# Optimization experiments

Measured on AMD Instinct MI355X. Metric: run time of the kernel, lower is better.

Reference implementation:

```python
"""Hybrid bidirectional encoder trunk: parallel HGRN2 (bidirectional gated linear recurrence with state expansion) and FNet (2-D DFT per channel group) branches on one shared pre-normalised input, merged by per-channel sigmoid gates, then one output projection and a residual add; final RMSNorm.

Inputs:  x_prompt (BATCH, SEQ, D_MODEL), x_sample (DEC_BATCH, DEC_SEQ, D_MODEL), weights stacked over DEPTH.
Outputs: (y_prompt (BATCH, SEQ, D_MODEL), y_sample (DEC_BATCH, DEC_SEQ, D_MODEL)).
"""
import jax, jax.numpy as jnp
from jax import lax

D_MODEL = 4096
BATCH = 2
SEQ = 8192
DEPTH = 1
DEC_BATCH = 8
DEC_SEQ = 2048

HG_HEADS = 32
HG_DK = D_MODEL // HG_HEADS
HG_DV = D_MODEL // HG_HEADS
D_A = HG_HEADS * HG_DV
CHUNK = 64
FN_GROUPS = 4
D_B = D_MODEL // 2
FN_CG = D_B // FN_GROUPS
N_IN = 5 * D_A + 2 * D_B + 2 * D_MODEL
EPS = 1e-6


def _rmsnorm(x, g):
    xf = x.astype(jnp.float32)
    y = xf * lax.rsqrt(jnp.mean(xf * xf, axis=-1, keepdims=True) + EPS)
    return (y * g.astype(jnp.float32)).astype(x.dtype)


def _gla_chunkwise(q, k, v, log_f):
    """S_t = diag(f_t) S_{t-1} + k_t v_t^T ; o_t = S_t^T q_t, chunkwise.
    q, k, log_f: (B, L, H, DK); v: (B, L, H, DV) -> o (B, L, H, DV) float32."""
    B, L, H, DK = q.shape
    DV = v.shape[-1]
    n = L // CHUNK

    def to_chunks(t):
        return t.astype(jnp.float32).reshape(B, n, CHUNK, H, t.shape[-1]).transpose(1, 0, 3, 2, 4)

    qc, kc, vc, gc = to_chunks(q), to_chunks(k), to_chunks(v), to_chunks(log_f)
    tri = jnp.tril(jnp.ones((CHUNK, CHUNK), dtype=bool))[None, None, :, :, None]

    def step(S, inp):
        qi, ki, vi, gi = inp
        b = jnp.cumsum(gi, axis=2)
        diff = b[:, :, :, None, :] - b[:, :, None, :, :]
        decay = jnp.exp(jnp.where(tri, diff, -jnp.inf))
        scores = jnp.einsum('bhtk,bhsk,bhtsk->bhts', qi, ki, decay)
        o = (jnp.einsum('bhts,bhsv->bhtv', scores, vi)
             + jnp.einsum('bhtk,bhkv->bhtv', qi * jnp.exp(b), S))
        b_last = b[:, :, -1:, :]
        S_new = (jnp.exp(b_last[:, :, 0, :])[..., None] * S
                 + jnp.einsum('bhsk,bhsv->bhkv', ki * jnp.exp(b_last - b), vi))
        return S_new, o

    S0 = jnp.zeros((B, H, DK, DV), jnp.float32)
    _, oc = lax.scan(step, S0, (qc, kc, vc, gc))
    return oc.transpose(1, 0, 3, 2, 4).reshape(B, L, H, DV)


def _forget(zf, lb):
    """f = lb + (1-lb) sigmoid(z); returns (log f, 1 - f) in float32."""
    zf = zf.astype(jnp.float32)
    f = lb + (1.0 - lb) * jax.nn.sigmoid(zf)
    return jnp.log(f), (1.0 - lb) * jax.nn.sigmoid(-zf)


def _layer(x, g_norm, w_in, lb_fwd, lb_bwd, g_head, w_a, w_b, w_o):
    B, L, _ = x.shape
    h = _rmsnorm(x, g_norm)
    z = h @ w_in
    splits = [D_A, 2 * D_A, 3 * D_A, 4 * D_A, 5 * D_A,
              5 * D_A + D_B, 5 * D_A + 2 * D_B, 5 * D_A + 2 * D_B + D_MODEL]
    q, zf_f, zf_b, i_v, gate_a, u_b, gate_b, m_a, m_b = jnp.split(z, splits, axis=-1)

    heads = lambda t: t.reshape(B, L, HG_HEADS, -1)
    qh = heads(jax.nn.silu(q.astype(jnp.float32)) * (HG_DK ** -0.5))
    vh = heads(i_v.astype(jnp.float32))
    logf_f, k_f = _forget(zf_f, lb_fwd)
    logf_b, k_b = _forget(zf_b, lb_bwd)
    o_f = _gla_chunkwise(qh, heads(k_f), vh, heads(logf_f))
    rev = lambda t: jnp.flip(t, axis=1)
    o_b = rev(_gla_chunkwise(rev(qh), rev(heads(k_b)), rev(vh), rev(heads(logf_b))))
    o = o_f + o_b
    o = o * lax.rsqrt(jnp.mean(o * o, axis=-1, keepdims=True) + EPS) * g_head.astype(jnp.float32)
    a_out = o.reshape(B, L, D_A).astype(x.dtype) * jax.nn.silu(gate_a)
    p_a = a_out @ w_a

    u = u_b.astype(jnp.float32).reshape(B, L, FN_GROUPS, FN_CG)
    fu = jnp.fft.fft2(u, axes=(1, 3), norm="ortho").real.reshape(B, L, D_B)
    b_out = fu.astype(x.dtype) * jax.nn.silu(gate_b)
    p_b = b_out @ w_b

    m = jax.nn.sigmoid(m_a) * p_a + jax.nn.sigmoid(m_b) * p_b
    return x + m @ w_o


def _trunk(x, norm_gain, w_in, lbs_fwd, lbs_bwd, head_norm_gain, w_branch_a, w_branch_b, w_out, final_norm_gain):
    for l in range(DEPTH):
        x = _layer(x, norm_gain[l], w_in[l], lbs_fwd[l], lbs_bwd[l], head_norm_gain[l],
                   w_branch_a[l], w_branch_b[l], w_out[l])
    return _rmsnorm(x, final_norm_gain)


def setup_inputs(seed: int = 0) -> dict:
    key = jax.random.key(seed)
    ks = jax.random.split(key, 12)
    f32 = jnp.float32
    return {
        "x_prompt": jax.random.normal(ks[0], (BATCH, SEQ, D_MODEL), f32),
        "x_sample": jax.random.normal(ks[1], (DEC_BATCH, DEC_SEQ, D_MODEL), f32),
        "norm_gain": 1.0 + 0.02 * jax.random.normal(ks[2], (DEPTH, D_MODEL), f32),
        "w_in": jax.random.normal(ks[3], (DEPTH, D_MODEL, N_IN), f32) * D_MODEL ** -0.5,
        "lower_bounds_fwd": 0.1 * jax.random.normal(ks[4], (DEPTH + 1, D_A), f32),
        "lower_bounds_bwd": 0.1 * jax.random.normal(ks[5], (DEPTH + 1, D_A), f32),
        "head_norm_gain": 1.0 + 0.02 * jax.random.normal(ks[6], (DEPTH, HG_HEADS, HG_DV), f32),
        "w_branch_a": jax.random.normal(ks[7], (DEPTH, D_A, D_MODEL), f32) * D_A ** -0.5,
        "w_branch_b": jax.random.normal(ks[8], (DEPTH, D_B, D_MODEL), f32) * D_B ** -0.5,
        "w_out": jax.random.normal(ks[9], (DEPTH, D_MODEL, D_MODEL), f32) * D_MODEL ** -0.5,
        "final_norm_gain": 1.0 + 0.02 * jax.random.normal(ks[10], (D_MODEL,), f32),
    }


def reference(x_prompt, x_sample, norm_gain, w_in, lower_bounds_fwd, lower_bounds_bwd,
              head_norm_gain, w_branch_a, w_branch_b, w_out, final_norm_gain):
    lbs_fwd = jnp.cumsum(jax.nn.softmax(lower_bounds_fwd.astype(jnp.float32), axis=0), axis=0)
    lbs_bwd = jnp.cumsum(jax.nn.softmax(lower_bounds_bwd.astype(jnp.float32), axis=0), axis=0)
    y_prompt = _trunk(x_prompt, norm_gain, w_in, lbs_fwd, lbs_bwd, head_norm_gain,
                      w_branch_a, w_branch_b, w_out, final_norm_gain)
    y_sample = _trunk(x_sample, norm_gain, w_in, lbs_fwd, lbs_bwd, head_norm_gain,
                      w_branch_a, w_branch_b, w_out, final_norm_gain)
    return (y_prompt, y_sample)
```

## Files before the change

### kernel.hip

```cpp
#include <hip/hip_runtime.h>
#include <cstdio>
#include <cstdint>

#define LAS __attribute__((address_space(3)))
#define GAS __attribute__((address_space(1)))
typedef unsigned short bf16_t;
typedef short bf16x8 __attribute__((ext_vector_type(8)));
typedef short bf16x4 __attribute__((ext_vector_type(4)));
typedef float f32x2 __attribute__((ext_vector_type(2)));
typedef float f32x4 __attribute__((ext_vector_type(4)));
typedef float f32x16 __attribute__((ext_vector_type(16)));
typedef unsigned u32x2 __attribute__((ext_vector_type(2)));
typedef unsigned u32x4 __attribute__((ext_vector_type(4)));

#ifndef MK_N_LAUNCHES
#define MK_N_LAUNCHES 1
#endif
#ifndef GLA_NAIVE
#define GLA_NAIVE 0
#endif

constexpr int D = 4096, TOK = 32768, NPT = 16384, LP = 8192, LSQ = 2048, NH = 32, DH = 128, DB = 2048, CG = 512;
constexpr int C_U = 20480, C_MA = 24576, C_MB = 28672;
constexpr float EPS = 1e-6f;
constexpr int N_PHASES = 10;

constexpr size_t MiB = 1u << 20;
constexpr size_t WS_CTL = 0, CTL_ZERO_BYTES = 1 * MiB;
constexpr size_t WS_LBF = 1 * MiB, WS_LBB = 1 * MiB + 16384;
constexpr size_t WS_WIN = 2 * MiB, WS_WA = 258 * MiB, WS_WB = 290 * MiB, WS_WO = 306 * MiB, WS_H = 338 * MiB;
constexpr size_t WS_Q = 594 * MiB, WS_KF = 850 * MiB, WS_KB = 1106 * MiB, WS_V = 1362 * MiB, WS_GA = 1618 * MiB;
constexpr size_t WS_DFTC = 1874 * MiB, WS_DFTS2 = 1876 * MiB, WS_BOUT = 1892 * MiB, WS_END = 2020 * MiB;
constexpr size_t WS_PA = WS_Q, WS_U = WS_KF, WS_SGB = WS_KF + 128 * MiB, WS_M = WS_KF, WS_ABT = WS_KB, WS_DFTS8 = WS_V, WS_PB = WS_GA;
constexpr size_t ABT_SAMPLE_OFF = (size_t)2 * 2048 * 16384;
constexpr int CW_TMO = 0, CW_BAR = 4096;

constexpr int RING_BYTES = 131072;
constexpr int LDSCTL_OFF = RING_BYTES, MISC_OFF = LDSCTL_OFF + 320;
constexpr int LDS_BYTES = 147456;
constexpr int NWAVES = 8;

typedef __bf16 bf16x2_t __attribute__((ext_vector_type(2)));
__device__ __forceinline__ unsigned cvt_pk_bf16(float lo, float hi) { f32x2 v = {lo, hi}; bf16x2_t b = __builtin_convertvector(v, bf16x2_t); return __builtin_bit_cast(unsigned, b); }
__device__ __forceinline__ float bf_lo(unsigned w) { return __uint_as_float(w << 16); }
__device__ __forceinline__ float bf_hi(unsigned w) { return __uint_as_float(w & 0xffff0000u); }
__device__ __forceinline__ float fexp(float x) { return __builtin_amdgcn_exp2f(x * 1.44269504089f); }
__device__ __forceinline__ float frcp(float x) { return __builtin_amdgcn_rcpf(x); }
__device__ __forceinline__ float fsig(float x) { return frcp(1.f + fexp(-x)); }
__device__ __forceinline__ float fsilu(float x) { return x * fsig(x); }
__device__ __forceinline__ float flog(float x) { return __builtin_amdgcn_logf(x) * 0.69314718056f; }
__device__ __forceinline__ float wave_sum(float v) {
#pragma unroll
    for (int o = 1; o < 64; o <<= 1) v += __shfl_xor(v, o);
    return v;
}
#define LDS_WAIT() asm volatile("s_waitcnt lgkmcnt(0)" ::: "memory")
#define VM_WAIT() asm volatile("s_waitcnt vmcnt(0)" ::: "memory")

namespace pg8 {
constexpr int BM = 256, BK = 64, HALF = 128, HTB = HALF * BK * 2, STAGE_BYTES = 8 * HTB, NXCD = 8, WGM = 8;
__host__ __device__ __forceinline__ int lds_byte(int r, int c) { const int st = (r >> 4) * 2 + (c >> 5), rr = r & 15, cc = c & 31, ob = rr * 64 + cc * 2; return st * 1024 + (ob ^ (((ob >> 9) & 1) << 5)); }
__host__ __device__ __forceinline__ void stage_rc(int b, int& R, int& C) { const int st = b / 1024, sb = b % 1024, swz = sb ^ (((sb >> 9) & 1) << 5); R = (st >> 1) * 16 + swz / 64; C = (st & 1) * 32 + (swz % 64) / 2; }
__host__ __device__ __forceinline__ int perm32(int rho) { const int n = rho >> 4, i = rho & 15; return 8 * (i >> 2) + 4 * n + (i & 3); }

struct Unit { int pm, pn; };
struct Ptrs { const char* a0; const char* a1; const char* b0; const char* b1; };

struct StaticOrder {
    int nM, nN, nwg, G, c;
    __host__ __device__ void init(int M, int N, int G_, int c_) { nM = M / BM; nN = N / BM; nwg = nM * nN; G = G_; c = c_; }
    __host__ __device__ bool next(int i, Unit& u) const {
        const long L = (long)i * G + c; if (L >= nwg) return false;
        int wgid = (int)L; { const int q = nwg / NXCD, r = nwg % NXCD, xcd = wgid % NXCD, off = wgid / NXCD; wgid = (xcd < r ? xcd * (q + 1) : r * (q + 1) + (xcd - r) * q) + off; }
        const int nig = WGM * nN, gid = wgid / nig, fm = gid * WGM, gsz = (nM - fm) < WGM ? (nM - fm) : WGM;
        u.pm = fm + ((wgid % nig) % gsz); u.pn = (wgid % nig) / gsz; return true;
    }
};

template <class P>
__device__ __forceinline__ void gemm_phase(LAS unsigned char* lds, const P& p) {
    const int tid = threadIdx.x, wid = __builtin_amdgcn_readfirstlane(tid >> 6), lane = tid & 63, wr = wid >> 2, wc = wid & 3, fr = lane & 15, fq = lane >> 4;
    const int nt = p.nt;
    unsigned voffA[2], voffB[2];
#pragma unroll
    for (int i = 0; i < 2; ++i) { int R, C; stage_rc(tid * 16 + i * 8192, R, C); const int Rb = P::PERM ? ((R & ~31) + perm32(R & 31)) : R;
        voffA[i] = (unsigned)(R * p.lda + C) * 2u; voffB[i] = (unsigned)(Rb * p.ldb + C) * 2u; }
    const size_t kstep = (size_t)(BK * 2);
    const unsigned ldsw = (unsigned)wid * 1024u;
    const int aoff = lds_byte(wr * 64 + fr, fq * 8), boff = lds_byte(wc * 32 + fr, fq * 8);
#define PG8_SA(b, h) (((b) * 2 + (h)) * HTB)
#define PG8_SB(b, h) ((4 + (b) * 2 + (h)) * HTB)
#define PG8_STAGE(bufoff, gbase, voff) do { _Pragma("unroll") for (int _i = 0; _i < 2; ++_i) \
        __builtin_amdgcn_global_load_lds((const unsigned*)((const char*)(gbase) + (voff)[_i]), (LAS unsigned*)(lds + (bufoff) + ldsw + _i * 8192), 16, 0, 0); } while (0)
#define PG8_LDA(dst, b, h) do { _Pragma("unroll") for (int m = 0; m < 4; ++m) _Pragma("unroll") for (int k = 0; k < 2; ++k) dst[m][k] = *(const LAS bf16x8*)(lds + PG8_SA(b, h) + aoff + m * 2048 + k * 1024); } while (0)
#define PG8_LDB(dst, b, h) do { _Pragma("unroll") for (int n = 0; n < 2; ++n) _Pragma("unroll") for (int k = 0; k < 2; ++k) dst[n][k] = *(const LAS bf16x8*)(lds + PG8_SB(b, h) + boff + n * 2048 + k * 1024); } while (0)
#define PG8_MMA(ai, bj, At, Bt) do { __builtin_amdgcn_s_setprio(1); _Pragma("unroll") for (int m = 0; m < 4; ++m) _Pragma("unroll") for (int n = 0; n < 2; ++n) _Pragma("unroll") for (int k = 0; k < 2; ++k) \
        acc[ai][bj][m][n] = __builtin_amdgcn_mfma_f32_16x16x32_bf16(Bt[n][k], At[m][k], acc[ai][bj][m][n], 0, 0, 0); __builtin_amdgcn_s_setprio(0); } while (0)
#define PG8_WAIT_V(n) asm volatile("s_waitcnt vmcnt(" #n ")" ::: "memory")
#define PG8_WAIT_L(n) asm volatile("s_waitcnt lgkmcnt(" #n ")" ::: "memory")
#define PG8_BAR __builtin_amdgcn_s_barrier()
#define PG8_SCHED __builtin_amdgcn_sched_barrier(0)
    Unit cur, nxt; int ui = 0;
    if (!p.next(0, cur)) return;
    f32x4 acc[2][2][4][2];
#pragma unroll
    for (int a = 0; a < 2; ++a)
#pragma unroll
        for (int b = 0; b < 2; ++b)
#pragma unroll
            for (int m = 0; m < 4; ++m)
#pragma unroll
                for (int n = 0; n < 2; ++n) acc[a][b][m][n] = (f32x4){0.f, 0.f, 0.f, 0.f};
    bf16x8 At[4][2], B0[2][2], B1[2][2];
    Ptrs cq; p.ptrs(cur, cq);
    PG8_STAGE(PG8_SB(0, 0), cq.b0, voffB); PG8_STAGE(PG8_SB(0, 1), cq.b1, voffB); PG8_STAGE(PG8_SA(0, 0), cq.a0, voffA); PG8_STAGE(PG8_SA(0, 1), cq.a1, voffA);
    if (wr == 1) PG8_BAR;
    PG8_WAIT_V(2); PG8_BAR;
    PG8_STAGE(PG8_SB(1, 0), cq.b0 + kstep, voffB); PG8_STAGE(PG8_SA(1, 0), cq.a0 + kstep, voffA); PG8_STAGE(PG8_SB(1, 1), cq.b1 + kstep, voffB);
    PG8_WAIT_V(6); PG8_BAR;
    for (;;) {
        const bool has_next = p.next(ui + 1, nxt);
        Ptrs nq = cq; if (has_next) p.ptrs(nxt, nq);
        for (int t = 0; t < nt; t += 2) {
            const bool last = (t == nt - 2);
            const size_t o1 = (size_t)(t + 1) * kstep, o2 = (size_t)(t + 2) * kstep;
            const char* a1_1 = cq.a1 + o1;
            const char* a2_0 = last ? nq.a0 : cq.a0 + o2; const char* a2_1 = last ? nq.a1 : cq.a1 + o2;
            const char* b2_0 = last ? nq.b0 : cq.b0 + o2; const char* b2_1 = last ? nq.b1 : cq.b1 + o2;
            PG8_LDB(B0, 0, 0); PG8_LDB(B1, 0, 1); PG8_SCHED; PG8_LDA(At, 0, 0); PG8_STAGE(PG8_SA(1, 1), a1_1, voffA);
            PG8_WAIT_V(8); PG8_WAIT_L(0); PG8_BAR; PG8_MMA(0, 0, At, B0); PG8_MMA(0, 1, At, B1); PG8_BAR; PG8_SCHED;
            PG8_LDA(At, 0, 1); PG8_STAGE(PG8_SB(0, 0), b2_0, voffB); PG8_STAGE(PG8_SB(0, 1), b2_1, voffB); PG8_STAGE(PG8_SA(0, 0), a2_0, voffA);
            PG8_WAIT_V(8); PG8_WAIT_L(0); PG8_BAR; PG8_MMA(1, 0, At, B0); PG8_MMA(1, 1, At, B1); PG8_BAR; PG8_SCHED;
            PG8_LDB(B0, 1, 0); PG8_LDB(B1, 1, 1); PG8_SCHED; PG8_LDA(At, 1, 0); PG8_STAGE(PG8_SA(0, 1), a2_1, voffA);
            PG8_WAIT_V(8); PG8_WAIT_L(0); PG8_BAR; PG8_MMA(0, 0, At, B0); PG8_MMA(0, 1, At, B1); PG8_BAR; PG8_SCHED;
            PG8_LDA(At, 1, 1); PG8_STAGE(PG8_SB(1, 0), b2_0 + kstep, voffB); PG8_STAGE(PG8_SB(1, 1), b2_1 + kstep, voffB); PG8_STAGE(PG8_SA(1, 0), a2_0 + kstep, voffA);
            PG8_WAIT_V(8); PG8_WAIT_L(0); PG8_BAR; PG8_MMA(1, 0, At, B0); PG8_MMA(1, 1, At, B1); PG8_BAR; PG8_SCHED;
        }
        if (wr == 0) PG8_BAR;
        p.epi(acc, cur, wr, wc, fr, fq);
        if (!has_next) break;
#pragma unroll
        for (int a = 0; a < 2; ++a)
#pragma unroll
            for (int b = 0; b < 2; ++b)
#pragma unroll
                for (int m = 0; m < 4; ++m)
#pragma unroll
                    for (int n = 0; n < 2; ++n) acc[a][b][m][n] = (f32x4){0.f, 0.f, 0.f, 0.f};
        cur = nxt; cq = nq; ++ui;
        if (wr == 1) PG8_BAR;
    }
    PG8_WAIT_V(0);
    PG8_BAR;
#undef PG8_SA
#undef PG8_SB
#undef PG8_STAGE
#undef PG8_LDA
#undef PG8_LDB
#undef PG8_MMA
#undef PG8_WAIT_V
#undef PG8_WAIT_L
#undef PG8_BAR
#undef PG8_SCHED
}
}

#define XB_TMO      128
#define XB_XCNT(j)  (256  + 64 * (j))
#define XB_XSUB(j)  (1280 + 64 * (j))
#define XB_XGEN(j)  (2304 + 64 * (j))
#define XB_TOP      3328
#define XB_TOPGEN   3392
#define XCD_BAR_WORDS 3456
#define XB_SPIN_CAP (1u << 18)
__device__ __forceinline__ unsigned xb_ld(unsigned* p)              { return __hip_atomic_load(p, __ATOMIC_RELAXED, __HIP_MEMORY_SCOPE_AGENT); }
__device__ __forceinline__ unsigned xb_add(unsigned* p, unsigned v) { return __hip_atomic_fetch_add(p, v, __ATOMIC_RELAXED, __HIP_MEMORY_SCOPE_AGENT); }
__device__ __forceinline__ unsigned xb_xcc_id() { return (unsigned)__builtin_amdgcn_s_getreg((3 << 11) | 20) & 0xFu; }
#define XB_SPIN(cond, bar) do { unsigned _sp = 0; while (cond) { __builtin_amdgcn_s_sleep(1); \
    if ((++_sp & 255u) == 0u) { if (xb_ld(&(bar)[XB_TMO])) break; if (_sp > XB_SPIN_CAP) { atomicAdd(&(bar)[XB_TMO], 1u); break; } } } } while (0)
struct XcdBarrier { unsigned* bar; unsigned x; volatile LAS unsigned* st; };
__device__ __forceinline__ XcdBarrier xcd_barrier_post(unsigned* bar, volatile LAS unsigned* st) {
    XcdBarrier b; b.bar = bar; b.x = xb_xcc_id(); b.st = st;
    if (threadIdx.x == 0) (void)xb_add(&bar[XB_XCNT(b.x)], 1u);
    return b;
}
__device__ __forceinline__ void xcd_barrier_complete(unsigned* bar, unsigned x, unsigned& nloc, unsigned& nx) {
    const unsigned G = gridDim.x * gridDim.y * gridDim.z;
    unsigned sum, cnt, mine, sp = 0u;
    for (;;) {
        sum = 0u; cnt = 0u; mine = 0u;
#pragma unroll
        for (unsigned j = 0; j < 16; ++j) { const unsigned c = xb_ld(&bar[XB_XCNT(j)]); sum += c; cnt += (c > 0u) ? 1u : 0u; mine = (j == x) ? c : mine; }
        if (sum == G) break;
        __builtin_amdgcn_s_sleep(1);
        if ((++sp & 255u) == 0u) { if (xb_ld(&bar[XB_TMO])) break; if (sp > XB_SPIN_CAP) { atomicAdd(&bar[XB_TMO], 1u); break; } }
    }
    nloc = mine > 0u ? mine : 1u; nx = cnt > 0u ? cnt : 1u;
}
__device__ __forceinline__ void xcd_barrier(const XcdBarrier& b) {
    asm volatile("s_waitcnt vmcnt(0)" ::: "memory");
    __syncthreads();
    if (threadIdx.x == 0) {
        unsigned* bar = b.bar;
        __builtin_amdgcn_s_waitcnt(0);
        unsigned nloc = b.st[0], nx = b.st[1];
        if (nloc == 0u) { xcd_barrier_complete(bar, b.x, nloc, nx); b.st[0] = nloc; b.st[1] = nx; }
        const unsigned old = xb_add(&bar[XB_XSUB(b.x)], 1u);
        const unsigned gen = old / nloc;
        if (old + 1u == (gen + 1u) * nloc) {
            __builtin_amdgcn_fence(__ATOMIC_RELEASE, "agent");
            asm volatile("s_waitcnt vmcnt(0)" ::: "memory");
            const unsigned og = xb_add(&bar[XB_TOP], 1u);
            const unsigned tg = og / nx;
            if (og + 1u == (tg + 1u) * nx) xb_add(&bar[XB_TOPGEN], 1u);
            else XB_SPIN(xb_ld(&bar[XB_TOPGEN]) == tg, bar);
            __builtin_amdgcn_fence(__ATOMIC_ACQUIRE, "agent");
            xb_add(&bar[XB_XGEN(b.x)], 1u);
            asm volatile("s_waitcnt vmcnt(0)" ::: "memory");
        } else {
            XB_SPIN(xb_ld(&bar[XB_XGEN(b.x)]) == gen, bar);
            __builtin_amdgcn_fence(__ATOMIC_ACQUIRE, "agent");
            asm volatile("s_waitcnt vmcnt(0)" ::: "memory");
        }
    }
    __syncthreads();
}

struct Ctx { unsigned char* ws; const float* xp; const float* xs; float* out; int G, c; };

template <class F> __device__ __forceinline__ void epi_store_bf16(const f32x4 (&acc)[2][2][4][2], bf16_t* tile  , size_t ldc, const F& f) {
#pragma unroll
    for (int ai = 0; ai < 2; ++ai)
#pragma unroll
        for (int m = 0; m < 4; ++m) { bf16_t* rowp = tile + (size_t)(ai * 128 + m * 16) * ldc;
#pragma unroll
            for (int bj = 0; bj < 2; ++bj) { f32x4 v0 = acc[ai][bj][m][0], v1 = acc[ai][bj][m][1];
                f(v0, v1, bj, ai * 128 + m * 16);
                u32x4 w; w.x = cvt_pk_bf16(v0[0], v0[1]); w.y = cvt_pk_bf16(v0[2], v0[3]); w.z = cvt_pk_bf16(v1[0], v1[1]); w.w = cvt_pk_bf16(v1[2], v1[3]);
                *(u32x4*)(rowp + bj * 128) = w; } }
}
struct FIdent { __device__ __forceinline__ void operator()(f32x4&, f32x4&, int, int) const {} };
struct FSilu { float s; __device__ __forceinline__ void operator()(f32x4& a, f32x4& b, int, int) const {
#pragma unroll
    for (int e = 0; e < 4; ++e) { a[e] = fsilu(a[e]) * s; b[e] = fsilu(b[e]) * s; } } };
struct FLogF { f32x4 lb[2][2]; __device__ __forceinline__ void operator()(f32x4& a, f32x4& b, int bj, int) const {
#pragma unroll
    for (int e = 0; e < 4; ++e) { const float l0 = lb[bj][0][e], l1 = lb[bj][1][e];
        a[e] = flog(l0 + (1.f - l0) * fsig(a[e])); b[e] = flog(l1 + (1.f - l1) * fsig(b[e])); } } };

struct ProbG1a {
    static constexpr bool PERM = true;
    pg8::StaticOrder S; int lda, ldb, nt; unsigned char* ws;
    __device__ __forceinline__ void init(const Ctx& c) { S.init(TOK, 20480, c.G, c.c); lda = D; ldb = D; nt = D / 64; ws = c.ws; }
    __device__ __forceinline__ bool next(int i, pg8::Unit& u) const { return S.next(i, u); }
    __device__ __forceinline__ void ptrs(const pg8::Unit& u, pg8::Ptrs& q) const {
        q.a0 = (const char*)(ws + WS_H) + (size_t)u.pm * 256 * D * 2; q.a1 = q.a0 + (size_t)128 * D * 2;
        q.b0 = (const char*)(ws + WS_WIN) + (size_t)u.pn * 256 * D * 2; q.b1 = q.b0 + (size_t)128 * D * 2; }
    __device__ __forceinline__ void epi(const f32x4 (&acc)[2][2][4][2], const pg8::Unit& u, int wr, int wc, int fr, int fq) const {
        const int seg = u.pn >> 4, colt = (u.pn & 15) * 256 + wc * 32 + 8 * fq, row0 = u.pm * 256 + wr * 64 + fr;
        bf16_t* tile = (bf16_t*)(ws + WS_Q + (size_t)seg * 256 * MiB) + (size_t)row0 * D + colt;
        if (seg == 0) { FSilu f{0.08838834764831845f}; epi_store_bf16(acc, tile, D, f); }
        else if (seg == 1 || seg == 2) { const float* lb = (const float*)(ws + (seg == 1 ? WS_LBF : WS_LBB)) + colt; FLogF f;
#pragma unroll
            for (int bj = 0; bj < 2; ++bj)
#pragma unroll
                for (int n = 0; n < 2; ++n) f.lb[bj][n] = *(const f32x4*)(lb + bj * 128 + 4 * n);
            epi_store_bf16(acc, tile, D, f); }
        else if (seg == 3) { FIdent f; epi_store_bf16(acc, tile, D, f); }
        else { FSilu f{1.f}; epi_store_bf16(acc, tile, D, f); }
    }
};
struct ProbPlain {
    static constexpr bool PERM = true;
    pg8::StaticOrder S; int lda, ldb, nt; const char* A; const char* B; bf16_t* C; int ldc;
    __device__ __forceinline__ void init(const Ctx& c, const void* A_, const void* B_, void* C_, int N, int K) { S.init(TOK, N, c.G, c.c); lda = K; ldb = K; nt = K / 64; A = (const char*)A_; B = (const char*)B_; C = (bf16_t*)C_; ldc = N; }
    __device__ __forceinline__ bool next(int i, pg8::Unit& u) const { return S.next(i, u); }
    __device__ __forceinline__ void ptrs(const pg8::Unit& u, pg8::Ptrs& q) const {
        q.a0 = A + (size_t)u.pm * 256 * lda * 2; q.a1 = q.a0 + (size_t)128 * lda * 2; q.b0 = B + (size_t)u.pn * 256 * ldb * 2; q.b1 = q.b0 + (size_t)128 * ldb * 2; }
    __device__ __forceinline__ void epi(const f32x4 (&acc)[2][2][4][2], const pg8::Unit& u, int wr, int wc, int fr, int fq) const {
        bf16_t* tile = C + (size_t)(u.pm * 256 + wr * 64 + fr) * ldc + u.pn * 256 + wc * 32 + 8 * fq; FIdent f; epi_store_bf16(acc, tile, ldc, f); }
};
struct ProbG1b {
    static constexpr bool PERM = true;
    pg8::StaticOrder S; int lda, ldb, nt; unsigned char* ws;
    __device__ __forceinline__ void init(const Ctx& c) { S.init(TOK, 4096, c.G, c.c); lda = D; ldb = D; nt = D / 64; ws = c.ws; }
    __device__ __forceinline__ bool next(int i, pg8::Unit& u) const { return S.next(i, u); }
    __device__ __forceinline__ void ptrs(const pg8::Unit& u, pg8::Ptrs& q) const {
        q.a0 = (const char*)(ws + WS_H) + (size_t)u.pm * 256 * D * 2; q.a1 = q.a0 + (size_t)128 * D * 2;
        q.b0 = (const char*)(ws + WS_WIN) + (size_t)(C_U + u.pn * 256) * D * 2; q.b1 = q.b0 + (size_t)128 * D * 2; }
    __device__ __forceinline__ void epi(const f32x4 (&acc)[2][2][4][2], const pg8::Unit& u, int wr, int wc, int fr, int fq) const {
        const int seg = u.pn >> 3, colt = (u.pn & 7) * 256 + wc * 32 + 8 * fq, row0 = u.pm * 256 + wr * 64 + fr;
        bf16_t* tile = (bf16_t*)(ws + (seg ? WS_SGB : WS_U)) + (size_t)row0 * DB + colt;
        if (seg == 0) { FIdent f; epi_store_bf16(acc, tile, DB, f); } else { FSilu f{1.f}; epi_store_bf16(acc, tile, DB, f); }
    }
};
struct ProbDft1 {
    static constexpr bool PERM = true;
    pg8::StaticOrder S; int lda, ldb, nt; unsigned char* ws;
    __device__ __forceinline__ void init(const Ctx& c) { S.init(4096, TOK, c.G, c.c); lda = CG; ldb = DB; nt = CG / 64; ws = c.ws; }
    __device__ __forceinline__ bool next(int i, pg8::Unit& u) const { return S.next(i, u); }
    __device__ __forceinline__ void ptrs(const pg8::Unit& u, pg8::Ptrs& q) const {
        const int g = u.pm >> 2, pmr = u.pm & 3;
        q.a0 = (const char*)(ws + WS_DFTC) + (size_t)pmr * 256 * CG * 2; q.a1 = q.a0 + (size_t)128 * CG * 2;
        q.b0 = (const char*)(ws + WS_U) + ((size_t)u.pn * 256 * DB + (size_t)g * CG) * 2; q.b1 = q.b0 + (size_t)128 * DB * 2; }
    __device__ __forceinline__ void epi(const f32x4 (&acc)[2][2][4][2], const pg8::Unit& u, int wr, int wc, int fr, int fq) const {
        const int g = u.pm >> 2, pmr = u.pm & 3, part = pmr >> 1, j0 = (pmr & 1) * 256 + wr * 64 + fr;
        const int tt = u.pn; size_t base; int L, l0;
        if (tt < 64) { L = LP; base = (size_t)(tt >> 5) * 2048 * (2 * LP); l0 = (tt & 31) * 256; }
        else { const int ts = tt - 64; L = LSQ; base = ABT_SAMPLE_OFF + (size_t)(ts >> 3) * 2048 * (2 * LSQ); l0 = (ts & 7) * 256; }
        bf16_t* tile = (bf16_t*)(ws + WS_ABT) + base + (size_t)(g * CG + j0) * (2 * L) + (size_t)part * L + l0 + wc * 32 + 8 * fq;
        FIdent f; epi_store_bf16(acc, tile, (size_t)2 * L, f);
    }
};
struct FMulG { const bf16_t* g; __device__ __forceinline__ void operator()(f32x4& a, f32x4& b, int bj, int roff) const {
    const u32x4 w = *(const u32x4*)(g + (size_t)roff * DB + bj * 128);
    a[0] *= bf_lo(w.x); a[1] *= bf_hi(w.x); a[2] *= bf_lo(w.y); a[3] *= bf_hi(w.y); b[0] *= bf_lo(w.z); b[1] *= bf_hi(w.z); b[2] *= bf_lo(w.w); b[3] *= bf_hi(w.w); } };
struct ProbDft2 {
    static constexpr bool PERM = true;
    pg8::StaticOrder S; int lda, ldb, nt; unsigned char* ws; int L, lshift; size_t abt_off, dfts_off; int tok0;
    __device__ __forceinline__ void init(const Ctx& c, int sample) { S.init(16384, DB, c.G, c.c); ws = c.ws;
        if (!sample) { L = LP; lshift = 5; abt_off = 0; dfts_off = WS_DFTS8; tok0 = 0; } else { L = LSQ; lshift = 3; abt_off = ABT_SAMPLE_OFF; dfts_off = WS_DFTS2; tok0 = NPT; }
        lda = 2 * L; ldb = 2 * L; nt = 2 * L / 64; }
    __device__ __forceinline__ bool next(int i, pg8::Unit& u) const { return S.next(i, u); }
    __device__ __forceinline__ void ptrs(const pg8::Unit& u, pg8::Ptrs& q) const {
        const int b = u.pm >> lshift, pml = u.pm & ((1 << lshift) - 1);
        q.a0 = (const char*)(ws + dfts_off) + (size_t)pml * 256 * (2 * L) * 2; q.a1 = q.a0 + (size_t)128 * (2 * L) * 2;
        q.b0 = (const char*)(ws + WS_ABT) + (abt_off + (size_t)b * 2048 * (2 * L) + (size_t)u.pn * 256 * (2 * L)) * 2; q.b1 = q.b0 + (size_t)128 * (2 * L) * 2; }
    __device__ __forceinline__ void epi(const f32x4 (&acc)[2][2][4][2], const pg8::Unit& u, int wr, int wc, int fr, int fq) const {
        const size_t off = (size_t)(tok0 + u.pm * 256 + wr * 64 + fr) * DB + u.pn * 256 + wc * 32 + 8 * fq;
        FMulG f{(const bf16_t*)(ws + WS_SGB) + off}; epi_store_bf16(acc, (bf16_t*)(ws + WS_BOUT) + off, DB, f);
    }
};
struct ProbMerge {
    static constexpr bool PERM = true;
    pg8::StaticOrder S; int lda, ldb, nt; unsigned char* ws;
    __device__ __forceinline__ void init(const Ctx& c) { S.init(TOK, 8192, c.G, c.c); lda = D; ldb = D; nt = D / 64; ws = c.ws; }
    __device__ __forceinline__ bool next(int i, pg8::Unit& u) const { return S.next(i, u); }
    __device__ __forceinline__ void ptrs(const pg8::Unit& u, pg8::Ptrs& q) const {
        q.a0 = (const char*)(ws + WS_H) + (size_t)u.pm * 256 * D * 2; q.a1 = q.a0 + (size_t)128 * D * 2;
        q.b0 = (const char*)(ws + WS_WIN) + (size_t)(C_MA + u.pn * 128) * D * 2; q.b1 = (const char*)(ws + WS_WIN) + (size_t)(C_MB + u.pn * 128) * D * 2; }
    __device__ __forceinline__ void epi(const f32x4 (&acc)[2][2][4][2], const pg8::Unit& u, int wr, int wc, int fr, int fq) const {
        const size_t off0 = (size_t)(u.pm * 256 + wr * 64 + fr) * D + u.pn * 128 + wc * 32 + 8 * fq;
        const bf16_t* pa = (const bf16_t*)(ws + WS_PA) + off0; const bf16_t* pb = (const bf16_t*)(ws + WS_PB) + off0; bf16_t* mo = (bf16_t*)(ws + WS_M) + off0;
#pragma unroll
        for (int ai = 0; ai < 2; ++ai)
#pragma unroll
            for (int m = 0; m < 4; ++m) { const size_t ro = (size_t)(ai * 128 + m * 16) * D;
                const u32x4 wa = *(const u32x4*)(pa + ro), wb = *(const u32x4*)(pb + ro);
                const f32x4 a0 = acc[ai][0][m][0], a1 = acc[ai][0][m][1], b0 = acc[ai][1][m][0], b1 = acc[ai][1][m][1];
                float r[8];
                r[0] = fsig(a0[0]) * bf_lo(wa.x) + fsig(b0[0]) * bf_lo(wb.x); r[1] = fsig(a0[1]) * bf_hi(wa.x) + fsig(b0[1]) * bf_hi(wb.x);
                r[2] = fsig(a0[2]) * bf_lo(wa.y) + fsig(b0[2]) * bf_lo(wb.y); r[3] = fsig(a0[3]) * bf_hi(wa.y) + fsig(b0[3]) * bf_hi(wb.y);
                r[4] = fsig(a1[0]) * bf_lo(wa.z) + fsig(b1[0]) * bf_lo(wb.z); r[5] = fsig(a1[1]) * bf_hi(wa.z) + fsig(b1[1]) * bf_hi(wb.z);
                r[6] = fsig(a1[2]) * bf_lo(wa.w) + fsig(b1[2]) * bf_lo(wb.w); r[7] = fsig(a1[3]) * bf_hi(wa.w) + fsig(b1[3]) * bf_hi(wb.w);
                u32x4 w; w.x = cvt_pk_bf16(r[0], r[1]); w.y = cvt_pk_bf16(r[2], r[3]); w.z = cvt_pk_bf16(r[4], r[5]); w.w = cvt_pk_bf16(r[6], r[7]);
                *(u32x4*)(mo + ro) = w; }
    }
};
struct ProbOut {
    static constexpr bool PERM = false;
    pg8::StaticOrder S; int lda, ldb, nt; unsigned char* ws; const float* xp; const float* xs; float* out;
    __device__ __forceinline__ void init(const Ctx& c) { S.init(TOK, D, c.G, c.c); lda = D; ldb = D; nt = D / 64; ws = c.ws; xp = c.xp; xs = c.xs; out = c.out; }
    __device__ __forceinline__ bool next(int i, pg8::Unit& u) const { return S.next(i, u); }
    __device__ __forceinline__ void ptrs(const pg8::Unit& u, pg8::Ptrs& q) const {
        q.a0 = (const char*)(ws + WS_M) + (size_t)u.pm * 256 * D * 2; q.a1 = q.a0 + (size_t)128 * D * 2;
        q.b0 = (const char*)(ws + WS_WO) + (size_t)u.pn * 256 * D * 2; q.b1 = q.b0 + (size_t)128 * D * 2; }
    __device__ __forceinline__ void epi(const f32x4 (&acc)[2][2][4][2], const pg8::Unit& u, int wr, int wc, int fr, int fq) const {
        const int row0 = u.pm * 256 + wr * 64 + fr, col0 = u.pn * 256 + wc * 32 + 4 * fq;
        const float* xb = (u.pm < 64) ? xp + (size_t)row0 * D : xs + (size_t)(row0 - NPT) * D;
        float* ob = out + (size_t)row0 * D;
#pragma unroll
        for (int ai = 0; ai < 2; ++ai)
#pragma unroll
            for (int m = 0; m < 4; ++m) { const size_t ro = (size_t)(ai * 128 + m * 16) * D + col0;
#pragma unroll
                for (int bj = 0; bj < 2; ++bj)
#pragma unroll
                    for (int n = 0; n < 2; ++n) { const f32x4 xv = *(const f32x4*)(xb + ro + bj * 128 + n * 16); *(f32x4*)(ob + ro + bj * 128 + n * 16) = acc[ai][bj][m][n] + xv; } }
    }
};

__device__ __forceinline__ unsigned f2bf(float f) { unsigned u = __builtin_bit_cast(unsigned, f); return (u + 0x7fffu + ((u >> 16) & 1u)) >> 16; }
__device__ __forceinline__ unsigned pk2(float lo, float hi) { return f2bf(lo) | (f2bf(hi) << 16); }
__device__ __forceinline__ void p0_transpose_item(const float* W, int K, int N, bf16_t* WT, LAS float* scr, int item, int lane) {
    const int nblk = N / 32, kb = item / nblk, nb = item % nblk, k0 = 64 * kb, n0 = 32 * nb;
#pragma unroll 8
    for (int i = 0; i < 32; ++i) { const int kk = 2 * i + (lane >> 5); scr[kk * 33 + (lane & 31)] = W[(size_t)(k0 + kk) * N + n0 + (lane & 31)]; }
    LDS_WAIT(); asm volatile("" ::: "memory");
    const int c = lane & 7;
#pragma unroll
    for (int j = 0; j < 4; ++j) { const int n = (lane >> 3) + 8 * j; const LAS float* s = scr + (8 * c) * 33 + n;
        u32x4 o; o.x = pk2(s[0 * 33], s[1 * 33]); o.y = pk2(s[2 * 33], s[3 * 33]); o.z = pk2(s[4 * 33], s[5 * 33]); o.w = pk2(s[6 * 33], s[7 * 33]);
        *(u32x4*)(WT + (size_t)(n0 + n) * K + k0 + 8 * c) = o; }
    LDS_WAIT(); asm volatile("" ::: "memory");
}
template <bool OUT_BF16> __device__ __forceinline__ void rms_row(const float* xrow, const float* g, void* orow, int lane) {
    const f32x4* xr = (const f32x4*)xrow + lane;
    f32x4 v[16]; float s = 0.f;
#pragma unroll
    for (int j = 0; j < 16; ++j) { v[j] = xr[64 * j]; s += (v[j].x * v[j].x + v[j].y * v[j].y) + (v[j].z * v[j].z + v[j].w * v[j].w); }
    const float rstd = 1.0f / sqrtf(wave_sum(s) * (1.f / D) + EPS);
    const f32x4* gr = (const f32x4*)g + lane;
#pragma unroll
    for (int j = 0; j < 16; ++j) { const f32x4 gv = gr[64 * j]; const f32x4 y = v[j] * rstd * gv;
        if (OUT_BF16) { u32x2 w; w.x = cvt_pk_bf16(y.x, y.y); w.y = cvt_pk_bf16(y.z, y.w); ((u32x2*)orow)[lane + 64 * j] = w; }
        else ((f32x4*)orow)[lane + 64 * j] = y; }
}

struct Args { const float* in[11]; float* out; unsigned char* ws; int ph_lo, ph_hi; };

__device__ __forceinline__ void gla_pair_info(int p, int& tok0, int& L, int& h) { h = p & 31; if (p < 64) { tok0 = (p >> 5) * LP; L = LP; } else { tok0 = NPT + ((p - 64) >> 5) * LSQ; L = LSQ; } }

#if GLA_NAIVE
__device__ __forceinline__ void gla_pair_naive(LAS unsigned char* lds, unsigned char* ws, const float* ghead, int p) {
    const int tid = threadIdx.x, lane = tid & 63, wave = tid >> 6;
    int tok0, L, h; gla_pair_info(p, tok0, L, h);
    const bf16_t* Q = (const bf16_t*)(ws + WS_Q); bf16_t* KF = (bf16_t*)(ws + WS_KF); const bf16_t* KB = (const bf16_t*)(ws + WS_KB);
    const bf16_t* V = (const bf16_t*)(ws + WS_V); bf16_t* GA = (bf16_t*)(ws + WS_GA);
    LAS float* Lq = (LAS float*)lds; LAS float* Lf = Lq + 16 * 128; LAS float* Lk = Lf + 16 * 128; LAS float* Lv = Lk + 16 * 128; LAS float* Lo = Lv + 16 * 128;
    const int v = tid & 127, kq = tid >> 7;
    for (int pass = 0; pass < 2; ++pass) {
        float S[32];
#pragma unroll
        for (int i = 0; i < 32; ++i) S[i] = 0.f;
        const bf16_t* F = pass ? KB : (const bf16_t*)KF;
        for (int blk = 0; blk < L / 16; ++blk) {
            { const int i = tid >> 5, c4 = (tid & 31) * 4; const int tau = blk * 16 + i; const int t = tok0 + (pass ? (L - 1 - tau) : tau);
              const size_t off = (size_t)t * D + h * DH + c4;
              const u32x2 wq = *(const u32x2*)(Q + off), wf = *(const u32x2*)(F + off), wv = *(const u32x2*)(V + off);
              const float lf0 = bf_lo(wf.x), lf1 = bf_hi(wf.x), lf2 = bf_lo(wf.y), lf3 = bf_hi(wf.y);
              const float f0 = fexp(lf0), f1 = fexp(lf1), f2 = fexp(lf2), f3 = fexp(lf3);
              *(LAS f32x4*)(Lq + i * 128 + c4) = (f32x4){bf_lo(wq.x), bf_hi(wq.x), bf_lo(wq.y), bf_hi(wq.y)};
              *(LAS f32x4*)(Lf + i * 128 + c4) = (f32x4){f0, f1, f2, f3};
              *(LAS f32x4*)(Lk + i * 128 + c4) = (f32x4){1.f - f0, 1.f - f1, 1.f - f2, 1.f - f3};
              *(LAS f32x4*)(Lv + i * 128 + c4) = (f32x4){bf_lo(wv.x), bf_hi(wv.x), bf_lo(wv.y), bf_hi(wv.y)}; }
            __syncthreads();
            for (int i = 0; i < 16; ++i) {
                const float vv = Lv[i * 128 + v]; float op = 0.f;
#pragma unroll
                for (int k4 = 0; k4 < 8; ++k4) {
                    const f32x4 f = *(const LAS f32x4*)(Lf + i * 128 + kq * 32 + k4 * 4), kx = *(const LAS f32x4*)(Lk + i * 128 + kq * 32 + k4 * 4), qx = *(const LAS f32x4*)(Lq + i * 128 + kq * 32 + k4 * 4);
#pragma unroll
                    for (int e = 0; e < 4; ++e) { S[k4 * 4 + e] = f[e] * S[k4 * 4 + e] + kx[e] * vv; op += S[k4 * 4 + e] * qx[e]; }
                }
                Lo[(i * 4 + kq) * 128 + v] = op;
            }
            __syncthreads();
#pragma unroll
            for (int j = 0; j < 2; ++j) { const int i = 2 * wave + j; const int tau = blk * 16 + i; const int t = tok0 + (pass ? (L - 1 - tau) : tau);
                const size_t off = (size_t)t * D + h * DH + 2 * lane;
                float o0 = 0.f, o1 = 0.f;
#pragma unroll
                for (int q = 0; q < 4; ++q) { const f32x2 x = *(const LAS f32x2*)(Lo + (i * 4 + q) * 128 + 2 * lane); o0 += x.x; o1 += x.y; }
                if (pass == 0) { *(unsigned*)(KF + off) = cvt_pk_bf16(o0, o1); }
                else { const unsigned wf = *(const unsigned*)(KF + off), wg = *(const unsigned*)(GA + off);
                    o0 += bf_lo(wf); o1 += bf_hi(wf);
                    const float ss = wave_sum(o0 * o0 + o1 * o1); const float rstd = 1.0f / sqrtf(ss * (1.f / DH) + EPS);
                    const f32x2 gh = *(const f32x2*)(ghead + h * DH + 2 * lane);
                    *(unsigned*)(GA + off) = cvt_pk_bf16(o0 * rstd * gh.x * bf_lo(wg), o1 * rstd * gh.y * bf_hi(wg)); }
            }
            __syncthreads();
        }
        VM_WAIT(); __syncthreads(); __builtin_amdgcn_fence(__ATOMIC_ACQUIRE, "agent"); VM_WAIT(); __syncthreads();
    }
}
#endif

constexpr int GL_QH = 0, GL_KT = 17408, GL_KTT = 34816, GL_VT = 53248, GL_ST = 71680, GL_SEG = 106496, GL_DV = 110592;
#define LBAR() do { asm volatile("s_waitcnt lgkmcnt(0)" ::: "memory"); __builtin_amdgcn_s_barrier(); asm volatile("" ::: "memory"); } while (0)
#define MFMA32(a, b, c) __builtin_amdgcn_mfma_f32_32x32x16_bf16((a), (b), (c), 0, 0, 0)
__device__ __forceinline__ void gla_pair_mfma(LAS unsigned char* lds, unsigned char* ws, const float* ghead, int p) {
    const int tid = threadIdx.x, lane = tid & 63, wave = __builtin_amdgcn_readfirstlane(tid >> 6);
    int tok0, L, h; gla_pair_info(p, tok0, L, h);
    const int nchunk = L >> 6, tq = wave >> 2, vt = wave & 3, l31 = lane & 31, hh = lane >> 5;
    const size_t colo = (size_t)h * DH + 2 * lane;
    const bf16_t* Q = (const bf16_t*)(ws + WS_Q) + colo; bf16_t* KF = (bf16_t*)(ws + WS_KF) + colo; const bf16_t* KB = (const bf16_t*)(ws + WS_KB) + colo;
    const bf16_t* V = (const bf16_t*)(ws + WS_V) + colo; bf16_t* GA = (bf16_t*)(ws + WS_GA) + colo;
    const f32x2 gh = *(const f32x2*)(ghead + h * DH + 2 * lane);
    for (int pass = 0; pass < 2; ++pass) {
        const bf16_t* F = pass ? KB : (const bf16_t*)KF;
        f32x16 s0, s1;
#pragma unroll
        for (int i = 0; i < 16; ++i) { s0[i] = 0.f; s1[i] = 0.f; }
        for (int i = tid; i < 34816 / 16; i += 512) ((LAS u32x4*)(lds + GL_ST))[i] = (u32x4){0u, 0u, 0u, 0u};
        unsigned cq[8], cf[8], cv[8];
        { const int tau0 = 8 * wave; const long t0 = tok0 + (pass ? (L - 1 - tau0) : tau0); const long stp = pass ? -1 : 1;
#pragma unroll
          for (int i = 0; i < 8; ++i) { const size_t ro = (size_t)(t0 + stp * i) * D; cq[i] = *(const unsigned*)(Q + ro); cf[i] = *(const unsigned*)(F + ro); cv[i] = *(const unsigned*)(V + ro); } }
        for (int c = 0; c < nchunk; ++c) {
            const int tau0 = 64 * c + 8 * wave; const long t0 = tok0 + (pass ? (L - 1 - tau0) : tau0); const long stp = pass ? -1 : 1;
            unsigned nq[8], nf[8], nv[8], cof[8], cga[8];
            if (c + 1 < nchunk) {
#pragma unroll
                for (int i = 0; i < 8; ++i) { const size_t ro = (size_t)(t0 + stp * (64 + i)) * D; nq[i] = *(const unsigned*)(Q + ro); nf[i] = *(const unsigned*)(F + ro); nv[i] = *(const unsigned*)(V + ro); }
            } else {
#pragma unroll
                for (int i = 0; i < 8; ++i) { nq[i] = 0u; nf[i] = 0u; nv[i] = 0u; }
            }
            if (pass) {
#pragma unroll
                for (int i = 0; i < 8; ++i) { const size_t ro = (size_t)(t0 + stp * i) * D; cof[i] = *(const unsigned*)(KF + ro); cga[i] = *(const unsigned*)(GA + ro); }
            } else {
#pragma unroll
                for (int i = 0; i < 8; ++i) { cof[i] = 0u; cga[i] = 0u; }
            }
            float b0[8], b1[8]; { float c0 = 0.f, c1 = 0.f;
#pragma unroll
                for (int i = 0; i < 8; ++i) { c0 += bf_lo(cf[i]); c1 += bf_hi(cf[i]); b0[i] = c0; b1[i] = c1; }
                *(LAS f32x2*)(lds + GL_SEG + (wave * 128 + 2 * lane) * 4) = (f32x2){c0, c1}; }
            LBAR();
            { float p0 = 0.f, p1 = 0.f;
#pragma unroll
              for (int w = 0; w < 7; ++w) if (w < wave) { const f32x2 x = *(const LAS f32x2*)(lds + GL_SEG + (w * 128 + 2 * lane) * 4); p0 += x.x; p1 += x.y; }
              unsigned kc0[4], kc1[4], vc0[4], vc1[4]; float kp0 = 0.f, kp1 = 0.f;
#pragma unroll
              for (int i = 0; i < 8; ++i) { const float bb0 = b0[i] + p0, bb1 = b1[i] + p1;
                  const float q0 = bf_lo(cq[i]) * fexp(bb0), q1 = bf_hi(cq[i]) * fexp(bb1);
                  const float k0 = (1.f - fexp(bf_lo(cf[i]))) * fexp(-bb0), k1 = (1.f - fexp(bf_hi(cf[i]))) * fexp(-bb1);
                  *(LAS unsigned*)(lds + GL_QH + (8 * wave + i) * 272 + 4 * lane) = cvt_pk_bf16(q0, q1);
                  *(LAS unsigned*)(lds + GL_KT + (8 * wave + i) * 272 + 4 * lane) = cvt_pk_bf16(k0, k1);
                  if (i & 1) { kc0[i >> 1] = cvt_pk_bf16(kp0, k0); kc1[i >> 1] = cvt_pk_bf16(kp1, k1); vc0[i >> 1] = (cv[i - 1] & 0xffffu) | (cv[i] << 16); vc1[i >> 1] = (cv[i - 1] >> 16) | (cv[i] & 0xffff0000u); }
                  else { kp0 = k0; kp1 = k1; } }
              if (wave == 7) *(LAS f32x2*)(lds + GL_DV + 2 * lane * 4) = (f32x2){fexp(b0[7] + p0), fexp(b1[7] + p1)};
              *(LAS u32x4*)(lds + GL_KTT + (2 * lane) * 144 + 16 * wave) = (u32x4){kc0[0], kc0[1], kc0[2], kc0[3]};
              *(LAS u32x4*)(lds + GL_KTT + (2 * lane + 1) * 144 + 16 * wave) = (u32x4){kc1[0], kc1[1], kc1[2], kc1[3]};
              *(LAS u32x4*)(lds + GL_VT + (2 * lane) * 144 + 16 * wave) = (u32x4){vc0[0], vc0[1], vc0[2], vc0[3]};
              *(LAS u32x4*)(lds + GL_VT + (2 * lane + 1) * 144 + 16 * wave) = (u32x4){vc1[0], vc1[1], vc1[2], vc1[3]}; }
            LBAR();
            f32x16 oacc;
#pragma unroll
            for (int i = 0; i < 16; ++i) oacc[i] = 0.f;
            bf16x8 qf[8];
#pragma unroll
            for (int ks = 0; ks < 8; ++ks) qf[ks] = *(const LAS bf16x8*)(lds + GL_QH + (32 * tq + l31) * 272 + hh * 16 + ks * 32);
#pragma unroll
            for (int ks = 0; ks < 8; ++ks) { const bf16x8 sb = *(const LAS bf16x8*)(lds + GL_ST + (32 * vt + l31) * 272 + hh * 16 + ks * 32); oacc = MFMA32(qf[ks], sb, oacc); }
            for (int st = 0; st <= tq; ++st) {
                f32x16 x;
#pragma unroll
                for (int i = 0; i < 16; ++i) x[i] = 0.f;
#pragma unroll
                for (int ks = 0; ks < 8; ++ks) { const bf16x8 ka = *(const LAS bf16x8*)(lds + GL_KT + (32 * st + l31) * 272 + hh * 16 + ks * 32); x = MFMA32(ka, qf[ks], x); }
                if (st == tq) {
#pragma unroll
                    for (int r = 0; r < 16; ++r) { const int sl = (r & 3) + 8 * (r >> 2) + 4 * hh; x[r] = (sl <= l31) ? x[r] : 0.f; }
                }
#pragma unroll
                for (int sp = 0; sp < 2; ++sp) {
                    u32x4 aw; aw.x = cvt_pk_bf16(x[8 * sp + 0], x[8 * sp + 1]); aw.y = cvt_pk_bf16(x[8 * sp + 2], x[8 * sp + 3]); aw.z = cvt_pk_bf16(x[8 * sp + 4], x[8 * sp + 5]); aw.w = cvt_pk_bf16(x[8 * sp + 6], x[8 * sp + 7]);
                    const LAS unsigned char* vp = lds + GL_VT + (32 * vt + l31) * 144 + 64 * st + 32 * sp + 8 * hh;
                    const u32x2 blo = *(const LAS u32x2*)vp, bhi = *(const LAS u32x2*)(vp + 16);
                    const u32x4 bw = (u32x4){blo.x, blo.y, bhi.x, bhi.y};
                    oacc = MFMA32(__builtin_bit_cast(bf16x8, aw), __builtin_bit_cast(bf16x8, bw), oacc);
                }
            }
#pragma unroll
            for (int ks = 0; ks < 4; ++ks) { const bf16x8 vb = *(const LAS bf16x8*)(lds + GL_VT + (32 * vt + l31) * 144 + hh * 16 + ks * 32);
                const bf16x8 ka0 = *(const LAS bf16x8*)(lds + GL_KTT + (64 * tq + l31) * 144 + hh * 16 + ks * 32), ka1 = *(const LAS bf16x8*)(lds + GL_KTT + (64 * tq + 32 + l31) * 144 + hh * 16 + ks * 32);
                s0 = MFMA32(ka0, vb, s0); s1 = MFMA32(ka1, vb, s1); }
#pragma unroll
            for (int g = 0; g < 4; ++g) { const f32x4 d0 = *(const LAS f32x4*)(lds + GL_DV + (64 * tq + 8 * g + 4 * hh) * 4), d1 = *(const LAS f32x4*)(lds + GL_DV + (64 * tq + 32 + 8 * g + 4 * hh) * 4);
#pragma unroll
                for (int e = 0; e < 4; ++e) { s0[4 * g + e] *= d0[e]; s1[4 * g + e] *= d1[e]; } }
            LBAR();
#pragma unroll
            for (int r = 0; r < 16; ++r) { const int tl = (r & 3) + 8 * (r >> 2) + 4 * hh; *(LAS float*)(lds + ((32 * tq + tl) * 132 + 32 * vt + l31) * 4) = oacc[r]; }
#pragma unroll
            for (int g = 0; g < 4; ++g) {
                *(LAS u32x2*)(lds + GL_ST + (32 * vt + l31) * 272 + (64 * tq + 8 * g + 4 * hh) * 2) = (u32x2){cvt_pk_bf16(s0[4 * g], s0[4 * g + 1]), cvt_pk_bf16(s0[4 * g + 2], s0[4 * g + 3])};
                *(LAS u32x2*)(lds + GL_ST + (32 * vt + l31) * 272 + (64 * tq + 32 + 8 * g + 4 * hh) * 2) = (u32x2){cvt_pk_bf16(s1[4 * g], s1[4 * g + 1]), cvt_pk_bf16(s1[4 * g + 2], s1[4 * g + 3])}; }
            LBAR();
#pragma unroll
            for (int i = 0; i < 8; ++i) { const size_t ro = (size_t)(t0 + stp * i) * D; f32x2 o = *(const LAS f32x2*)(lds + ((8 * wave + i) * 132 + 2 * lane) * 4);
                if (pass == 0) { *(unsigned*)(KF + ro) = cvt_pk_bf16(o.x, o.y); }
                else { o.x += bf_lo(cof[i]); o.y += bf_hi(cof[i]);
                    const float ss = wave_sum(o.x * o.x + o.y * o.y); const float rstd = 1.0f / sqrtf(ss * (1.f / DH) + EPS);
                    *(unsigned*)(GA + ro) = cvt_pk_bf16(o.x * rstd * gh.x * bf_lo(cga[i]), o.y * rstd * gh.y * bf_hi(cga[i])); } }
#pragma unroll
            for (int i = 0; i < 8; ++i) { cq[i] = nq[i]; cf[i] = nf[i]; cv[i] = nv[i]; }
        }
        VM_WAIT(); __syncthreads(); __builtin_amdgcn_fence(__ATOMIC_ACQUIRE, "agent"); VM_WAIT(); __syncthreads();
    }
}

__device__ __forceinline__ void gla_phase(LAS unsigned char* lds, unsigned char* ws, const float* ghead, int vcu, int G) {
#if GLA_NAIVE
#define GLA_PAIR gla_pair_naive
#else
#define GLA_PAIR gla_pair_mfma
#endif
    if (G == 256) { GLA_PAIR(lds, ws, ghead, vcu); if (vcu >= 64 && vcu < 128) GLA_PAIR(lds, ws, ghead, vcu + 192); }
    else { for (int p = vcu; p < 320; p += G) GLA_PAIR(lds, ws, ghead, p); }
}

__global__ void __launch_bounds__(NWAVES * 64, 2) fwd_kernel(Args args) {
    extern __shared__ __attribute__((aligned(16))) unsigned char lds_raw[];
    LAS unsigned char* lds = (LAS unsigned char*)lds_raw;
    volatile LAS unsigned* MISC = (volatile LAS unsigned*)(lds + MISC_OFF);
    const int tid = threadIdx.x, lane = tid & 63, wave = __builtin_amdgcn_readfirstlane(tid >> 6);
    const int G = gridDim.x; const int bx = blockIdx.x; const int vcu = (G % 8 == 0) ? (bx % 8) * (G / 8) + bx / 8 : bx;
    unsigned char* ws = args.ws;
    unsigned* ctl = (unsigned*)(ws + WS_CTL);
    for (int u = tid; u < (LDS_BYTES - LDSCTL_OFF) / 4; u += NWAVES * 64) ((LAS unsigned*)(lds + LDSCTL_OFF))[u] = 0u;
    __syncthreads();
    XcdBarrier bar; bar.bar = ctl + CW_BAR; bar.x = 0; bar.st = nullptr;
    if (MK_N_LAUNCHES == 1) bar = xcd_barrier_post(ctl + CW_BAR, MISC + 8);
    const int lo = args.ph_lo, hi = args.ph_hi;
#define IN(k) (lo <= (k) && (k) < hi)
#define BOTH(k) (IN(k) && IN((k) + 1))
#define GRID_BAR() do { if (MK_N_LAUNCHES == 1) xcd_barrier(bar); } while (0)
    Ctx cx; cx.ws = ws; cx.xp = args.in[0]; cx.xs = args.in[1]; cx.out = args.out; cx.G = G; cx.c = bx;
    const int gw = vcu * NWAVES + wave, NGW = G * NWAVES;

    if (IN(0)) {
        LAS float* scr = (LAS float*)(lds + wave * 16384);
        const float* w_in = args.in[3]; const float* w_a = args.in[7]; const float* w_b = args.in[8]; const float* w_o = args.in[9];
        constexpr int I_IN = (D / 64) * (32768 / 32), I_A = (D / 64) * (D / 32), I_B = (DB / 64) * (D / 32), I_O = I_A;
        for (int it = gw; it < I_IN + I_A + I_B + I_O; it += NGW) {
            int r = it;
            if (r < I_IN) { p0_transpose_item(w_in, D, 32768, (bf16_t*)(ws + WS_WIN), scr, r, lane); continue; } r -= I_IN;
            if (r < I_A) { p0_transpose_item(w_a, D, D, (bf16_t*)(ws + WS_WA), scr, r, lane); continue; } r -= I_A;
            if (r < I_B) { p0_transpose_item(w_b, DB, D, (bf16_t*)(ws + WS_WB), scr, r, lane); continue; } r -= I_B;
            p0_transpose_item(w_o, D, D, (bf16_t*)(ws + WS_WO), scr, r, lane);
        }
        for (int m = gw; m < TOK; m += NGW) { const float* xr = (m < NPT) ? args.in[0] + (size_t)m * D : args.in[1] + (size_t)(m - NPT) * D;
            rms_row<true>(xr, args.in[2], (bf16_t*)(ws + WS_H) + (size_t)m * D, lane); }
        for (int i = bx * 512 + tid; i < 2 * D; i += G * 512) { const float* lbp = (i < D) ? args.in[4] : args.in[5]; const int c = i & (D - 1);
            const float a0 = lbp[c], a1 = lbp[D + c]; ((float*)(ws + (i < D ? WS_LBF : WS_LBB)))[c] = 1.0f / (1.0f + expf(a1 - a0)); }
        for (int i = bx * 512 + tid; i < 1024 * 512; i += G * 512) { const int r = i >> 9, c = i & 511, j = r & 511, part = r >> 9; const float ph = (float)((j * c) & 511) * (1.f / 512.f);
            const float vv = (part ? __builtin_amdgcn_sinf(ph) : __builtin_amdgcn_cosf(ph)) * 0.04419417382415922f; ((bf16_t*)(ws + WS_DFTC))[i] = (bf16_t)f2bf(vv); }
        if (BOTH(0)) GRID_BAR();
    }
    if (IN(1)) { ProbG1a P; P.init(cx); pg8::gemm_phase(lds, P); if (BOTH(1)) GRID_BAR(); }
    if (IN(2)) { gla_phase(lds, ws, args.in[6], vcu, G); if (BOTH(2)) GRID_BAR(); }
    if (IN(3)) {
        { ProbPlain P; P.init(cx, ws + WS_GA, ws + WS_WA, ws + WS_PA, D, D); pg8::gemm_phase(lds, P); }
        { ProbG1b P; P.init(cx); pg8::gemm_phase(lds, P); }
        for (size_t i = ((size_t)bx * 512 + tid) * 2; i < (size_t)LP * 2 * LP; i += (size_t)G * 1024) { const int lp = (int)(i >> 14), kk = (int)(i & 16383), part = kk >> 13, l = kk & 8191;
            const float p0 = (float)((lp * l) & 8191) * (1.f / 8192.f), p1 = (float)((lp * (l + 1)) & 8191) * (1.f / 8192.f); const float sc = 0.011048543456039806f;
            const float v0 = part ? -__builtin_amdgcn_sinf(p0) : __builtin_amdgcn_cosf(p0), v1 = part ? -__builtin_amdgcn_sinf(p1) : __builtin_amdgcn_cosf(p1);
            *(unsigned*)((bf16_t*)(ws + WS_DFTS8) + i) = cvt_pk_bf16(v0 * sc, v1 * sc); }
        for (size_t i = ((size_t)bx * 512 + tid) * 2; i < (size_t)LSQ * 2 * LSQ; i += (size_t)G * 1024) { const int lp = (int)(i >> 12), kk = (int)(i & 4095), part = kk >> 11, l = kk & 2047;
            const float p0 = (float)((lp * l) & 2047) * (1.f / 2048.f), p1 = (float)((lp * (l + 1)) & 2047) * (1.f / 2048.f); const float sc = 0.022097086912079608f;
            const float v0 = part ? -__builtin_amdgcn_sinf(p0) : __builtin_amdgcn_cosf(p0), v1 = part ? -__builtin_amdgcn_sinf(p1) : __builtin_amdgcn_cosf(p1);
            *(unsigned*)((bf16_t*)(ws + WS_DFTS2) + i) = cvt_pk_bf16(v0 * sc, v1 * sc); }
        if (BOTH(3)) GRID_BAR();
    }
    if (IN(4)) { ProbDft1 P; P.init(cx); pg8::gemm_phase(lds, P); if (BOTH(4)) GRID_BAR(); }
    if (IN(5)) { { ProbDft2 P; P.init(cx, 0); pg8::gemm_phase(lds, P); } { ProbDft2 P; P.init(cx, 1); pg8::gemm_phase(lds, P); } if (BOTH(5)) GRID_BAR(); }
    if (IN(6)) { ProbPlain P; P.init(cx, ws + WS_BOUT, ws + WS_WB, ws + WS_PB, D, DB); pg8::gemm_phase(lds, P); if (BOTH(6)) GRID_BAR(); }
    if (IN(7)) { ProbMerge P; P.init(cx); pg8::gemm_phase(lds, P); if (BOTH(7)) GRID_BAR(); }
    if (IN(8)) { ProbOut P; P.init(cx); pg8::gemm_phase(lds, P); if (BOTH(8)) GRID_BAR(); }
    if (IN(9)) { for (int m = gw; m < TOK; m += NGW) rms_row<false>(args.out + (size_t)m * D, args.in[10], args.out + (size_t)m * D, lane); }
#undef IN
#undef BOTH
#undef GRID_BAR
}

extern "C" void kernel_launch(void* const* d_in, const int* in_sizes, int n_in, void* d_out, int out_size, void* d_ws, size_t ws_size, hipStream_t stream) {
    static int grid = 0;
    if (grid == 0) {
        if (n_in != 11 || ws_size < WS_END) { fprintf(stderr, "kernel_launch: need 11 inputs and >= %zu bytes of workspace (got %d, %zu)\n", (size_t)WS_END, n_in, ws_size); grid = -1; return; }
        int dev = 0, cus = 0;
        if (hipGetDevice(&dev) != hipSuccess || hipDeviceGetAttribute(&cus, hipDeviceAttributeMultiprocessorCount, dev) != hipSuccess) { grid = -1; return; }
        if (hipFuncSetAttribute((const void*)fwd_kernel, hipFuncAttributeMaxDynamicSharedMemorySize, LDS_BYTES) != hipSuccess) { fprintf(stderr, "kernel_launch: hipFuncSetAttribute failed\n"); grid = -1; return; }
        int per_cu = 0;
        if (hipOccupancyMaxActiveBlocksPerMultiprocessor(&per_cu, (const void*)fwd_kernel, NWAVES * 64, LDS_BYTES) != hipSuccess || per_cu < 1) fprintf(stderr, "kernel_launch: occupancy query reports %d\n", per_cu);
        (void)hipGetLastError();
        grid = cus;
    }
    if (grid < 0) return;
    (void)hipMemsetAsync((char*)d_ws + WS_CTL, 0, CTL_ZERO_BYTES, stream);
    Args a{};
    for (int i = 0; i < 11; ++i) a.in[i] = (const float*)d_in[i];
    a.out = (float*)d_out; a.ws = (unsigned char*)d_ws;
    if (MK_N_LAUNCHES == 1) { a.ph_lo = 0; a.ph_hi = N_PHASES; hipLaunchKernelGGL(fwd_kernel, dim3(grid), dim3(NWAVES * 64), LDS_BYTES, stream, a); }
    else for (int li = 0; li < N_PHASES; ++li) { a.ph_lo = li; a.ph_hi = li + 1; hipLaunchKernelGGL(fwd_kernel, dim3(grid), dim3(NWAVES * 64), LDS_BYTES, stream, a); }
}
```

Baseline: 12.80 ms.

## Store forget gates as f16 linear values and restructure GLA pass epilogue

The input-projection epilogue now writes the forget gates as f16 linear values instead of bf16 log values. The GLA chunk loop builds its decay factors from running products and reciprocals rather than cumulative sums followed by exp, which removes most transcendental calls per element. The bidirectional pass is split into a templated per-direction function with wider vectorised epilogue loads and stores. A REP repeat-macro scaffold is also added, but it is set to 1 everywhere. Products of gates can underflow or lose precision compared with the log-space sums, particularly over 64-token chunks.

Measured after the change: 12.22 ms. -4.6%, faster.

```diff
diff --git a/kernel.hip b/kernel.hip
--- a/kernel.hip
+++ b/kernel.hip
@@ -24,6 +24,7 @@
 constexpr int C_U = 20480, C_MA = 24576, C_MB = 28672;
 constexpr float EPS = 1e-6f;
 constexpr int N_PHASES = 10;
+constexpr int REP[10] = {1, 1, 1, 1, 1, 1, 1, 1, 1, 1};
 
 constexpr size_t MiB = 1u << 20;
 constexpr size_t WS_CTL = 0, CTL_ZERO_BYTES = 1 * MiB;
@@ -42,6 +43,9 @@
 
 typedef __bf16 bf16x2_t __attribute__((ext_vector_type(2)));
 __device__ __forceinline__ unsigned cvt_pk_bf16(float lo, float hi) { f32x2 v = {lo, hi}; bf16x2_t b = __builtin_convertvector(v, bf16x2_t); return __builtin_bit_cast(unsigned, b); }
+typedef _Float16 half2_t __attribute__((ext_vector_type(2)));
+__device__ __forceinline__ unsigned cvt_pk_f16(float lo, float hi) { f32x2 v = {lo, hi}; half2_t b = __builtin_convertvector(v, half2_t); return __builtin_bit_cast(unsigned, b); }
+__device__ __forceinline__ f32x2 unpk_f16(unsigned w) { const half2_t b = __builtin_bit_cast(half2_t, w); return __builtin_convertvector(b, f32x2); }
 __device__ __forceinline__ float bf_lo(unsigned w) { return __uint_as_float(w << 16); }
 __device__ __forceinline__ float bf_hi(unsigned w) { return __uint_as_float(w & 0xffff0000u); }
 __device__ __forceinline__ float fexp(float x) { return __builtin_amdgcn_exp2f(x * 1.44269504089f); }
@@ -228,7 +232,7 @@
 
 struct Ctx { unsigned char* ws; const float* xp; const float* xs; float* out; int G, c; };
 
-template <class F> __device__ __forceinline__ void epi_store_bf16(const f32x4 (&acc)[2][2][4][2], bf16_t* tile  , size_t ldc, const F& f) {
+template <bool F16 = false, class F> __device__ __forceinline__ void epi_store_bf16(const f32x4 (&acc)[2][2][4][2], bf16_t* tile  , size_t ldc, const F& f) {
 #pragma unroll
     for (int ai = 0; ai < 2; ++ai)
 #pragma unroll
@@ -236,7 +240,9 @@
 #pragma unroll
             for (int bj = 0; bj < 2; ++bj) { f32x4 v0 = acc[ai][bj][m][0], v1 = acc[ai][bj][m][1];
                 f(v0, v1, bj, ai * 128 + m * 16);
-                u32x4 w; w.x = cvt_pk_bf16(v0[0], v0[1]); w.y = cvt_pk_bf16(v0[2], v0[3]); w.z = cvt_pk_bf16(v1[0], v1[1]); w.w = cvt_pk_bf16(v1[2], v1[3]);
+                u32x4 w;
+                if (F16) { w.x = cvt_pk_f16(v0[0], v0[1]); w.y = cvt_pk_f16(v0[2], v0[3]); w.z = cvt_pk_f16(v1[0], v1[1]); w.w = cvt_pk_f16(v1[2], v1[3]); }
+                else { w.x = cvt_pk_bf16(v0[0], v0[1]); w.y = cvt_pk_bf16(v0[2], v0[3]); w.z = cvt_pk_bf16(v1[0], v1[1]); w.w = cvt_pk_bf16(v1[2], v1[3]); }
                 *(u32x4*)(rowp + bj * 128) = w; } }
 }
 struct FIdent { __device__ __forceinline__ void operator()(f32x4&, f32x4&, int, int) const {} };
@@ -246,7 +252,7 @@
 struct FLogF { f32x4 lb[2][2]; __device__ __forceinline__ void operator()(f32x4& a, f32x4& b, int bj, int) const {
 #pragma unroll
     for (int e = 0; e < 4; ++e) { const float l0 = lb[bj][0][e], l1 = lb[bj][1][e];
-        a[e] = flog(l0 + (1.f - l0) * fsig(a[e])); b[e] = flog(l1 + (1.f - l1) * fsig(b[e])); } } };
+        a[e] = l0 + (1.f - l0) * fsig(a[e]); b[e] = l1 + (1.f - l1) * fsig(b[e]); } } };
 
 struct ProbG1a {
     static constexpr bool PERM = true;
@@ -265,7 +271,7 @@
             for (int bj = 0; bj < 2; ++bj)
 #pragma unroll
                 for (int n = 0; n < 2; ++n) f.lb[bj][n] = *(const f32x4*)(lb + bj * 128 + 4 * n);
-            epi_store_bf16(acc, tile, D, f); }
+            epi_store_bf16<true>(acc, tile, D, f); }
         else if (seg == 3) { FIdent f; epi_store_bf16(acc, tile, D, f); }
         else { FSilu f{1.f}; epi_store_bf16(acc, tile, D, f); }
     }
@@ -469,118 +475,134 @@
 constexpr int GL_QH = 0, GL_KT = 17408, GL_KTT = 34816, GL_VT = 53248, GL_ST = 71680, GL_SEG = 106496, GL_DV = 110592;
 #define LBAR() do { asm volatile("s_waitcnt lgkmcnt(0)" ::: "memory"); __builtin_amdgcn_s_barrier(); asm volatile("" ::: "memory"); } while (0)
 #define MFMA32(a, b, c) __builtin_amdgcn_mfma_f32_32x32x16_bf16((a), (b), (c), 0, 0, 0)
-__device__ __forceinline__ void gla_pair_mfma(LAS unsigned char* lds, unsigned char* ws, const float* ghead, int p) {
+template <int PASS>
+__device__ __forceinline__ void gla_pass(LAS unsigned char* lds, unsigned char* ws, const float* ghead, int tok0, int L, int h) {
     const int tid = threadIdx.x, lane = tid & 63, wave = __builtin_amdgcn_readfirstlane(tid >> 6);
-    int tok0, L, h; gla_pair_info(p, tok0, L, h);
     const int nchunk = L >> 6, tq = wave >> 2, vt = wave & 3, l31 = lane & 31, hh = lane >> 5;
     const size_t colo = (size_t)h * DH + 2 * lane;
-    const bf16_t* Q = (const bf16_t*)(ws + WS_Q) + colo; bf16_t* KF = (bf16_t*)(ws + WS_KF) + colo; const bf16_t* KB = (const bf16_t*)(ws + WS_KB) + colo;
-    const bf16_t* V = (const bf16_t*)(ws + WS_V) + colo; bf16_t* GA = (bf16_t*)(ws + WS_GA) + colo;
-    const f32x2 gh = *(const f32x2*)(ghead + h * DH + 2 * lane);
-    for (int pass = 0; pass < 2; ++pass) {
-        const bf16_t* F = pass ? KB : (const bf16_t*)KF;
-        f32x16 s0, s1;
-#pragma unroll
-        for (int i = 0; i < 16; ++i) { s0[i] = 0.f; s1[i] = 0.f; }
-        for (int i = tid; i < 34816 / 16; i += 512) ((LAS u32x4*)(lds + GL_ST))[i] = (u32x4){0u, 0u, 0u, 0u};
-        unsigned cq[8], cf[8], cv[8];
-        { const int tau0 = 8 * wave; const long t0 = tok0 + (pass ? (L - 1 - tau0) : tau0); const long stp = pass ? -1 : 1;
-#pragma unroll
-          for (int i = 0; i < 8; ++i) { const size_t ro = (size_t)(t0 + stp * i) * D; cq[i] = *(const unsigned*)(Q + ro); cf[i] = *(const unsigned*)(F + ro); cv[i] = *(const unsigned*)(V + ro); } }
-        for (int c = 0; c < nchunk; ++c) {
-            const int tau0 = 64 * c + 8 * wave; const long t0 = tok0 + (pass ? (L - 1 - tau0) : tau0); const long stp = pass ? -1 : 1;
-            unsigned nq[8], nf[8], nv[8], cof[8], cga[8];
-            if (c + 1 < nchunk) {
-#pragma unroll
-                for (int i = 0; i < 8; ++i) { const size_t ro = (size_t)(t0 + stp * (64 + i)) * D; nq[i] = *(const unsigned*)(Q + ro); nf[i] = *(const unsigned*)(F + ro); nv[i] = *(const unsigned*)(V + ro); }
-            } else {
-#pragma unroll
-                for (int i = 0; i < 8; ++i) { nq[i] = 0u; nf[i] = 0u; nv[i] = 0u; }
+    const bf16_t* Q = (const bf16_t*)(ws + WS_Q) + colo; const bf16_t* F = (const bf16_t*)(ws + (PASS ? WS_KB : WS_KF)) + colo; const bf16_t* V = (const bf16_t*)(ws + WS_V) + colo;
+    const int er = lane >> 3, ec = (lane & 7) * 16;
+    bf16_t* KFe = (bf16_t*)(ws + WS_KF) + (size_t)h * DH + ec; bf16_t* GAe = (bf16_t*)(ws + WS_GA) + (size_t)h * DH + ec;
+    f32x4 ghv[4];
+#pragma unroll
+    for (int j = 0; j < 4; ++j) ghv[j] = *(const f32x4*)(ghead + h * DH + ec + 4 * j);
+    const long stp = PASS ? -1 : 1;
+    f32x16 s0, s1;
+#pragma unroll
+    for (int i = 0; i < 16; ++i) { s0[i] = 0.f; s1[i] = 0.f; }
+    for (int i = tid; i < 34816 / 16; i += 512) ((LAS u32x4*)(lds + GL_ST))[i] = (u32x4){0u, 0u, 0u, 0u};
+    unsigned cq[8], cf[8], cv[8];
+    { const int tau0 = 8 * wave; const long t0 = tok0 + (PASS ? (L - 1 - tau0) : tau0);
+#pragma unroll
+      for (int i = 0; i < 8; ++i) { const size_t ro = (size_t)(t0 + stp * i) * D; cq[i] = *(const unsigned*)(Q + ro); cf[i] = *(const unsigned*)(F + ro); cv[i] = *(const unsigned*)(V + ro); } }
+    for (int c = 0; c < nchunk; ++c) {
+        const int tau0 = 64 * c + 8 * wave; const long t0 = tok0 + (PASS ? (L - 1 - tau0) : tau0);
+        const int adv = (c + 1 < nchunk) ? 64 : 0;
+        unsigned nq[8], nf[8], nv[8];
+#pragma unroll
+        for (int i = 0; i < 8; ++i) { const size_t ro = (size_t)(t0 + stp * (adv + i)) * D; nq[i] = *(const unsigned*)(Q + ro); nf[i] = *(const unsigned*)(F + ro); nv[i] = *(const unsigned*)(V + ro); }
+        const size_t ero = (size_t)(t0 + stp * er) * D;
+        u32x4 wof[2], wga[2];
+        if (PASS) { wof[0] = *(const u32x4*)(KFe + ero); wof[1] = *(const u32x4*)(KFe + ero + 8); wga[0] = *(const u32x4*)(GAe + ero); wga[1] = *(const u32x4*)(GAe + ero + 8); }
+        float f0[8], f1[8], e0[8], e1[8]; { float r0 = 1.f, r1 = 1.f;
+#pragma unroll
+            for (int i = 0; i < 8; ++i) { const f32x2 fv = unpk_f16(cf[i]); f0[i] = fv.x; f1[i] = fv.y; r0 *= fv.x; r1 *= fv.y; e0[i] = r0; e1[i] = r1; }
+            *(LAS f32x2*)(lds + GL_SEG + (wave * 128 + 2 * lane) * 4) = (f32x2){r0, r1}; }
+        LBAR();
+        { float p0 = 1.f, p1 = 1.f;
+#pragma unroll
+          for (int w = 0; w < 7; ++w) if (w < wave) { const f32x2 x = *(const LAS f32x2*)(lds + GL_SEG + (w * 128 + 2 * lane) * 4); p0 *= x.x; p1 *= x.y; }
+          unsigned kc0[4], kc1[4], vc0[4], vc1[4]; float kp0 = 0.f, kp1 = 0.f;
+#pragma unroll
+          for (int i = 0; i < 8; ++i) { const float ee0 = e0[i] * p0, ee1 = e1[i] * p1;
+              const float q0 = bf_lo(cq[i]) * ee0, q1 = bf_hi(cq[i]) * ee1;
+              const float k0 = (1.f - f0[i]) * frcp(ee0), k1 = (1.f - f1[i]) * frcp(ee1);
+              *(LAS unsigned*)(lds + GL_QH + (8 * wave + i) * 272 + 4 * lane) = cvt_pk_bf16(q0, q1);
+              *(LAS unsigned*)(lds + GL_KT + (8 * wave + i) * 272 + 4 * lane) = cvt_pk_bf16(k0, k1);
+              if (i & 1) { kc0[i >> 1] = cvt_pk_bf16(kp0, k0); kc1[i >> 1] = cvt_pk_bf16(kp1, k1); vc0[i >> 1] = (cv[i - 1] & 0xffffu) | (cv[i] << 16); vc1[i >> 1] = (cv[i - 1] >> 16) | (cv[i] & 0xffff0000u); }
+              else { kp0 = k0; kp1 = k1; } }
+          if (wave == 7) *(LAS f32x2*)(lds + GL_DV + 2 * lane * 4) = (f32x2){e0[7] * p0, e1[7] * p1};
+          *(LAS u32x4*)(lds + GL_KTT + (2 * lane) * 144 + 16 * wave) = (u32x4){kc0[0], kc0[1], kc0[2], kc0[3]};
+          *(LAS u32x4*)(lds + GL_KTT + (2 * lane + 1) * 144 + 16 * wave) = (u32x4){kc1[0], kc1[1], kc1[2], kc1[3]};
+          *(LAS u32x4*)(lds + GL_VT + (2 * lane) * 144 + 16 * wave) = (u32x4){vc0[0], vc0[1], vc0[2], vc0[3]};
+          *(LAS u32x4*)(lds + GL_VT + (2 * lane + 1) * 144 + 16 * wave) = (u32x4){vc1[0], vc1[1], vc1[2], vc1[3]}; }
+        LBAR();
+        f32x16 oacc;
+#pragma unroll
+        for (int i = 0; i < 16; ++i) oacc[i] = 0.f;
+        bf16x8 qf[8];
+#pragma unroll
+        for (int ks = 0; ks < 8; ++ks) qf[ks] = *(const LAS bf16x8*)(lds + GL_QH + (32 * tq + l31) * 272 + hh * 16 + ks * 32);
+#pragma unroll
+        for (int ks = 0; ks < 8; ++ks) { const bf16x8 sb = *(const LAS bf16x8*)(lds + GL_ST + (32 * vt + l31) * 272 + hh * 16 + ks * 32); oacc = MFMA32(qf[ks], sb, oacc); }
+        for (int st = 0; st <= tq; ++st) {
+            f32x16 x;
+#pragma unroll
+            for (int i = 0; i < 16; ++i) x[i] = 0.f;
+#pragma unroll
+            for (int ks = 0; ks < 8; ++ks) { const bf16x8 ka = *(const LAS bf16x8*)(lds + GL_KT + (32 * st + l31) * 272 + hh * 16 + ks * 32); x = MFMA32(ka, qf[ks], x); }
+            if (st == tq) {
+#pragma unroll
+                for (int r = 0; r < 16; ++r) { const int sl = (r & 3) + 8 * (r >> 2) + 4 * hh; x[r] = (sl <= l31) ? x[r] : 0.f; }
             }
-            if (pass) {
-#pragma unroll
-                for (int i = 0; i < 8; ++i) { const size_t ro = (size_t)(t0 + stp * i) * D; cof[i] = *(const unsigned*)(KF + ro); cga[i] = *(const unsigned*)(GA + ro); }
-            } else {
-#pragma unroll
-                for (int i = 0; i < 8; ++i) { cof[i] = 0u; cga[i] = 0u; }
+#pragma unroll
+            for (int sp = 0; sp < 2; ++sp) {
+                u32x4 aw; aw.x = cvt_pk_bf16(x[8 * sp + 0], x[8 * sp + 1]); aw.y = cvt_pk_bf16(x[8 * sp + 2], x[8 * sp + 3]); aw.z = cvt_pk_bf16(x[8 * sp + 4], x[8 * sp + 5]); aw.w = cvt_pk_bf16(x[8 * sp + 6], x[8 * sp + 7]);
+                const LAS unsigned char* vp = lds + GL_VT + (32 * vt + l31) * 144 + 64 * st + 32 * sp + 8 * hh;
+                const u32x2 blo = *(const LAS u32x2*)vp, bhi = *(const LAS u32x2*)(vp + 16);
+                const u32x4 bw = (u32x4){blo.x, blo.y, bhi.x, bhi.y};
+                oacc = MFMA32(__builtin_bit_cast(bf16x8, aw), __builtin_bit_cast(bf16x8, bw), oacc);
             }
-            float b0[8], b1[8]; { float c0 = 0.f, c1 = 0.f;
-#pragma unroll
-                for (int i = 0; i < 8; ++i) { c0 += bf_lo(cf[i]); c1 += bf_hi(cf[i]); b0[i] = c0; b1[i] = c1; }
-                *(LAS f32x2*)(lds + GL_SEG + (wave * 128 + 2 * lane) * 4) = (f32x2){c0, c1}; }
-            LBAR();
-            { float p0 = 0.f, p1 = 0.f;
-#pragma unroll
-              for (int w = 0; w < 7; ++w) if (w < wave) { const f32x2 x = *(const LAS f32x2*)(lds + GL_SEG + (w * 128 + 2 * lane) * 4); p0 += x.x; p1 += x.y; }
-              unsigned kc0[4], kc1[4], vc0[4], vc1[4]; float kp0 = 0.f, kp1 = 0.f;
-#pragma unroll
-              for (int i = 0; i < 8; ++i) { const float bb0 = b0[i] + p0, bb1 = b1[i] + p1;
-                  const float q0 = bf_lo(cq[i]) * fexp(bb0), q1 = bf_hi(cq[i]) * fexp(bb1);
-                  const float k0 = (1.f - fexp(bf_lo(cf[i]))) * fexp(-bb0), k1 = (1.f - fexp(bf_hi(cf[i]))) * fexp(-bb1);
-                  *(LAS unsigned*)(lds + GL_QH + (8 * wave + i) * 272 + 4 * lane) = cvt_pk_bf16(q0, q1);
-                  *(LAS unsigned*)(lds + GL_KT + (8 * wave + i) * 272 + 4 * lane) = cvt_pk_bf16(k0, k1);
-                  if (i & 1) { kc0[i >> 1] = cvt_pk_bf16(kp0, k0); kc1[i >> 1] = cvt_pk_bf16(kp1, k1); vc0[i >> 1] = (cv[i - 1] & 0xffffu) | (cv[i] << 16); vc1[i >> 1] = (cv[i - 1] >> 16) | (cv[i] & 0xffff0000u); }
-                  else { kp0 = k0; kp1 = k1; } }
-              if (wave == 7) *(LAS f32x2*)(lds + GL_DV + 2 * lane * 4) = (f32x2){fexp(b0[7] + p0), fexp(b1[7] + p1)};
-              *(LAS u32x4*)(lds + GL_KTT + (2 * lane) * 144 + 16 * wave) = (u32x4){kc0[0], kc0[1], kc0[2], kc0[3]};
-              *(LAS u32x4*)(lds + GL_KTT + (2 * lane + 1) * 144 + 16 * wave) = (u32x4){kc1[0], kc1[1], kc1[2], kc1[3]};
-              *(LAS u32x4*)(lds + GL_VT + (2 * lane) * 144 + 16 * wave) = (u32x4){vc0[0], vc0[1], vc0[2], vc0[3]};
-              *(LAS u32x4*)(lds + GL_VT + (2 * lane + 1) * 144 + 16 * wave) = (u32x4){vc1[0], vc1[1], vc1[2], vc1[3]}; }
-            LBAR();
-            f32x16 oacc;
-#pragma unroll
-            for (int i = 0; i < 16; ++i) oacc[i] = 0.f;
-            bf16x8 qf[8];
-#pragma unroll
-            for (int ks = 0; ks < 8; ++ks) qf[ks] = *(const LAS bf16x8*)(lds + GL_QH + (32 * tq + l31) * 272 + hh * 16 + ks * 32);
-#pragma unroll
-            for (int ks = 0; ks < 8; ++ks) { const bf16x8 sb = *(const LAS bf16x8*)(lds + GL_ST + (32 * vt + l31) * 272 + hh * 16 + ks * 32); oacc = MFMA32(qf[ks], sb, oacc); }
-            for (int st = 0; st <= tq; ++st) {
-                f32x16 x;
-#pragma unroll
-                for (int i = 0; i < 16; ++i) x[i] = 0.f;
-#pragma unroll
-                for (int ks = 0; ks < 8; ++ks) { const bf16x8 ka = *(const LAS bf16x8*)(lds + GL_KT + (32 * st + l31) * 272 + hh * 16 + ks * 32); x = MFMA32(ka, qf[ks], x); }
-                if (st == tq) {
-#pragma unroll
-                    for (int r = 0; r < 16; ++r) { const int sl = (r & 3) + 8 * (r >> 2) + 4 * hh; x[r] = (sl <= l31) ? x[r] : 0.f; }
-                }
-#pragma unroll
-                for (int sp = 0; sp < 2; ++sp) {
-                    u32x4 aw; aw.x = cvt_pk_bf16(x[8 * sp + 0], x[8 * sp + 1]); aw.y = cvt_pk_bf16(x[8 * sp + 2], x[8 * sp + 3]); aw.z = cvt_pk_bf16(x[8 * sp + 4], x[8 * sp + 5]); aw.w = cvt_pk_bf16(x[8 * sp + 6], x[8 * sp + 7]);
-                    const LAS unsigned char* vp = lds + GL_VT + (32 * vt + l31) * 144 + 64 * st + 32 * sp + 8 * hh;
-                    const u32x2 blo = *(const LAS u32x2*)vp, bhi = *(const LAS u32x2*)(vp + 16);
-                    const u32x4 bw = (u32x4){blo.x, blo.y, bhi.x, bhi.y};
-                    oacc = MFMA32(__builtin_bit_cast(bf16x8, aw), __builtin_bit_cast(bf16x8, bw), oacc);
-                }
-            }
-#pragma unroll
-            for (int ks = 0; ks < 4; ++ks) { const bf16x8 vb = *(const LAS bf16x8*)(lds + GL_VT + (32 * vt + l31) * 144 + hh * 16 + ks * 32);
-                const bf16x8 ka0 = *(const LAS bf16x8*)(lds + GL_KTT + (64 * tq + l31) * 144 + hh * 16 + ks * 32), ka1 = *(const LAS bf16x8*)(lds + GL_KTT + (64 * tq + 32 + l31) * 144 + hh * 16 + ks * 32);
-                s0 = MFMA32(ka0, vb, s0); s1 = MFMA32(ka1, vb, s1); }
-#pragma unroll
-            for (int g = 0; g < 4; ++g) { const f32x4 d0 = *(const LAS f32x4*)(lds + GL_DV + (64 * tq + 8 * g + 4 * hh) * 4), d1 = *(const LAS f32x4*)(lds + GL_DV + (64 * tq + 32 + 8 * g + 4 * hh) * 4);
-#pragma unroll
-                for (int e = 0; e < 4; ++e) { s0[4 * g + e] *= d0[e]; s1[4 * g + e] *= d1[e]; } }
-            LBAR();
-#pragma unroll
-            for (int r = 0; r < 16; ++r) { const int tl = (r & 3) + 8 * (r >> 2) + 4 * hh; *(LAS float*)(lds + ((32 * tq + tl) * 132 + 32 * vt + l31) * 4) = oacc[r]; }
-#pragma unroll
-            for (int g = 0; g < 4; ++g) {
-                *(LAS u32x2*)(lds + GL_ST + (32 * vt + l31) * 272 + (64 * tq + 8 * g + 4 * hh) * 2) = (u32x2){cvt_pk_bf16(s0[4 * g], s0[4 * g + 1]), cvt_pk_bf16(s0[4 * g + 2], s0[4 * g + 3])};
-                *(LAS u32x2*)(lds + GL_ST + (32 * vt + l31) * 272 + (64 * tq + 32 + 8 * g + 4 * hh) * 2) = (u32x2){cvt_pk_bf16(s1[4 * g], s1[4 * g + 1]), cvt_pk_bf16(s1[4 * g + 2], s1[4 * g + 3])}; }
-            LBAR();
-#pragma unroll
-            for (int i = 0; i < 8; ++i) { const size_t ro = (size_t)(t0 + stp * i) * D; f32x2 o = *(const LAS f32x2*)(lds + ((8 * wave + i) * 132 + 2 * lane) * 4);
-                if (pass == 0) { *(unsigned*)(KF + ro) = cvt_pk_bf16(o.x, o.y); }
-                else { o.x += bf_lo(cof[i]); o.y += bf_hi(cof[i]);
-                    const float ss = wave_sum(o.x * o.x + o.y * o.y); const float rstd = 1.0f / sqrtf(ss * (1.f / DH) + EPS);
-                    *(unsigned*)(GA + ro) = cvt_pk_bf16(o.x * rstd * gh.x * bf_lo(cga[i]), o.y * rstd * gh.y * bf_hi(cga[i])); } }
-#pragma unroll
-            for (int i = 0; i < 8; ++i) { cq[i] = nq[i]; cf[i] = nf[i]; cv[i] = nv[i]; }
         }
-        VM_WAIT(); __syncthreads(); __builtin_amdgcn_fence(__ATOMIC_ACQUIRE, "agent"); VM_WAIT(); __syncthreads();
-    }
+#pragma unroll
+        for (int ks = 0; ks < 4; ++ks) { const bf16x8 vb = *(const LAS bf16x8*)(lds + GL_VT + (32 * vt + l31) * 144 + hh * 16 + ks * 32);
+            const bf16x8 ka0 = *(const LAS bf16x8*)(lds + GL_KTT + (64 * tq + l31) * 144 + hh * 16 + ks * 32), ka1 = *(const LAS bf16x8*)(lds + GL_KTT + (64 * tq + 32 + l31) * 144 + hh * 16 + ks * 32);
+            s0 = MFMA32(ka0, vb, s0); s1 = MFMA32(ka1, vb, s1); }
+#pragma unroll
+        for (int g = 0; g < 4; ++g) { const f32x4 d0 = *(const LAS f32x4*)(lds + GL_DV + (64 * tq + 8 * g + 4 * hh) * 4), d1 = *(const LAS f32x4*)(lds + GL_DV + (64 * tq + 32 + 8 * g + 4 * hh) * 4);
+#pragma unroll
+            for (int e = 0; e < 4; ++e) { s0[4 * g + e] *= d0[e]; s1[4 * g + e] *= d1[e]; } }
+        LBAR();
+#pragma unroll
+        for (int r = 0; r < 16; ++r) { const int tl = (r & 3) + 8 * (r >> 2) + 4 * hh; *(LAS float*)(lds + ((32 * tq + tl) * 132 + 32 * vt + l31) * 4) = oacc[r]; }
+#pragma unroll
+        for (int g = 0; g < 4; ++g) {
+            *(LAS u32x2*)(lds + GL_ST + (32 * vt + l31) * 272 + (64 * tq + 8 * g + 4 * hh) * 2) = (u32x2){cvt_pk_bf16(s0[4 * g], s0[4 * g + 1]), cvt_pk_bf16(s0[4 * g + 2], s0[4 * g + 3])};
+            *(LAS u32x2*)(lds + GL_ST + (32 * vt + l31) * 272 + (64 * tq + 32 + 8 * g + 4 * hh) * 2) = (u32x2){cvt_pk_bf16(s1[4 * g], s1[4 * g + 1]), cvt_pk_bf16(s1[4 * g + 2], s1[4 * g + 3])}; }
+        LBAR();
+        { f32x4 o4[4];
+#pragma unroll
+          for (int j = 0; j < 4; ++j) o4[j] = *(const LAS f32x4*)(lds + ((8 * wave + er) * 132 + ec + 4 * j) * 4);
+          if (PASS == 0) {
+              u32x4 w0, w1; w0.x = cvt_pk_bf16(o4[0].x, o4[0].y); w0.y = cvt_pk_bf16(o4[0].z, o4[0].w); w0.z = cvt_pk_bf16(o4[1].x, o4[1].y); w0.w = cvt_pk_bf16(o4[1].z, o4[1].w);
+              w1.x = cvt_pk_bf16(o4[2].x, o4[2].y); w1.y = cvt_pk_bf16(o4[2].z, o4[2].w); w1.z = cvt_pk_bf16(o4[3].x, o4[3].y); w1.w = cvt_pk_bf16(o4[3].z, o4[3].w);
+              *(u32x4*)(KFe + ero) = w0; *(u32x4*)(KFe + ero + 8) = w1;
+          } else {
+              o4[0] += (f32x4){bf_lo(wof[0].x), bf_hi(wof[0].x), bf_lo(wof[0].y), bf_hi(wof[0].y)}; o4[1] += (f32x4){bf_lo(wof[0].z), bf_hi(wof[0].z), bf_lo(wof[0].w), bf_hi(wof[0].w)};
+              o4[2] += (f32x4){bf_lo(wof[1].x), bf_hi(wof[1].x), bf_lo(wof[1].y), bf_hi(wof[1].y)}; o4[3] += (f32x4){bf_lo(wof[1].z), bf_hi(wof[1].z), bf_lo(wof[1].w), bf_hi(wof[1].w)};
+              float ss = 0.f;
+#pragma unroll
+              for (int j = 0; j < 4; ++j) ss += (o4[j].x * o4[j].x + o4[j].y * o4[j].y) + (o4[j].z * o4[j].z + o4[j].w * o4[j].w);
+              ss += __shfl_xor(ss, 1); ss += __shfl_xor(ss, 2); ss += __shfl_xor(ss, 4);
+              const float rstd = 1.0f / sqrtf(ss * (1.f / DH) + EPS);
+#pragma unroll
+              for (int j = 0; j < 4; ++j) o4[j] = o4[j] * rstd * ghv[j];
+              u32x4 w0, w1;
+              w0.x = cvt_pk_bf16(o4[0].x * bf_lo(wga[0].x), o4[0].y * bf_hi(wga[0].x)); w0.y = cvt_pk_bf16(o4[0].z * bf_lo(wga[0].y), o4[0].w * bf_hi(wga[0].y));
+              w0.z = cvt_pk_bf16(o4[1].x * bf_lo(wga[0].z), o4[1].y * bf_hi(wga[0].z)); w0.w = cvt_pk_bf16(o4[1].z * bf_lo(wga[0].w), o4[1].w * bf_hi(wga[0].w));
+              w1.x = cvt_pk_bf16(o4[2].x * bf_lo(wga[1].x), o4[2].y * bf_hi(wga[1].x)); w1.y = cvt_pk_bf16(o4[2].z * bf_lo(wga[1].y), o4[2].w * bf_hi(wga[1].y));
+              w1.z = cvt_pk_bf16(o4[3].x * bf_lo(wga[1].z), o4[3].y * bf_hi(wga[1].z)); w1.w = cvt_pk_bf16(o4[3].z * bf_lo(wga[1].w), o4[3].w * bf_hi(wga[1].w));
+              *(u32x4*)(GAe + ero) = w0; *(u32x4*)(GAe + ero + 8) = w1;
+          } }
+#pragma unroll
+        for (int i = 0; i < 8; ++i) { asm volatile("" : "+v"(nq[i]), "+v"(nf[i]), "+v"(nv[i])); cq[i] = nq[i]; cf[i] = nf[i]; cv[i] = nv[i]; }
+    }
+    VM_WAIT(); __syncthreads(); __builtin_amdgcn_fence(__ATOMIC_ACQUIRE, "agent"); VM_WAIT(); __syncthreads();
+}
+__device__ __forceinline__ void gla_pair_mfma(LAS unsigned char* lds, unsigned char* ws, const float* ghead, int p) {
+    int tok0, L, h; gla_pair_info(p, tok0, L, h);
+    gla_pass<0>(lds, ws, ghead, tok0, L, h);
+    gla_pass<1>(lds, ws, ghead, tok0, L, h);
 }
 
 __device__ __forceinline__ void gla_phase(LAS unsigned char* lds, unsigned char* ws, const float* ghead, int vcu, int G) {
@@ -593,26 +615,7 @@
     else { for (int p = vcu; p < 320; p += G) GLA_PAIR(lds, ws, ghead, p); }
 }
 
-__global__ void __launch_bounds__(NWAVES * 64, 2) fwd_kernel(Args args) {
-    extern __shared__ __attribute__((aligned(16))) unsigned char lds_raw[];
-    LAS unsigned char* lds = (LAS unsigned char*)lds_raw;
-    volatile LAS unsigned* MISC = (volatile LAS unsigned*)(lds + MISC_OFF);
-    const int tid = threadIdx.x, lane = tid & 63, wave = __builtin_amdgcn_readfirstlane(tid >> 6);
-    const int G = gridDim.x; const int bx = blockIdx.x; const int vcu = (G % 8 == 0) ? (bx % 8) * (G / 8) + bx / 8 : bx;
-    unsigned char* ws = args.ws;
-    unsigned* ctl = (unsigned*)(ws + WS_CTL);
-    for (int u = tid; u < (LDS_BYTES - LDSCTL_OFF) / 4; u += NWAVES * 64) ((LAS unsigned*)(lds + LDSCTL_OFF))[u] = 0u;
-    __syncthreads();
-    XcdBarrier bar; bar.bar = ctl + CW_BAR; bar.x = 0; bar.st = nullptr;
-    if (MK_N_LAUNCHES == 1) bar = xcd_barrier_post(ctl + CW_BAR, MISC + 8);
-    const int lo = args.ph_lo, hi = args.ph_hi;
-#define IN(k) (lo <= (k) && (k) < hi)
-#define BOTH(k) (IN(k) && IN((k) + 1))
-#define GRID_BAR() do { if (MK_N_LAUNCHES == 1) xcd_barrier(bar); } while (0)
-    Ctx cx; cx.ws = ws; cx.xp = args.in[0]; cx.xs = args.in[1]; cx.out = args.out; cx.G = G; cx.c = bx;
-    const int gw = vcu * NWAVES + wave, NGW = G * NWAVES;
-
-    if (IN(0)) {
+__device__ __forceinline__ void p0_body(const Args& args, unsigned char* ws, LAS unsigned char* lds, int G, int bx, int tid, int lane, int wave, int gw, int NGW) {
         LAS float* scr = (LAS float*)(lds + wave * 16384);
         const float* w_in = args.in[3]; const float* w_a = args.in[7]; const float* w_b = args.in[8]; const float* w_o = args.in[9];
         constexpr int I_IN = (D / 64) * (32768 / 32), I_A = (D / 64) * (D / 32), I_B = (DB / 64) * (D / 32), I_O = I_A;
@@ -629,13 +632,36 @@
             const float a0 = lbp[c], a1 = lbp[D + c]; ((float*)(ws + (i < D ? WS_LBF : WS_LBB)))[c] = 1.0f / (1.0f + expf(a1 - a0)); }
         for (int i = bx * 512 + tid; i < 1024 * 512; i += G * 512) { const int r = i >> 9, c = i & 511, j = r & 511, part = r >> 9; const float ph = (float)((j * c) & 511) * (1.f / 512.f);
             const float vv = (part ? __builtin_amdgcn_sinf(ph) : __builtin_amdgcn_cosf(ph)) * 0.04419417382415922f; ((bf16_t*)(ws + WS_DFTC))[i] = (bf16_t)f2bf(vv); }
+        }
+
+__global__ void __launch_bounds__(NWAVES * 64, 2) fwd_kernel(Args args) {
+    extern __shared__ __attribute__((aligned(16))) unsigned char lds_raw[];
+    LAS unsigned char* lds = (LAS unsigned char*)lds_raw;
+    volatile LAS unsigned* MISC = (volatile LAS unsigned*)(lds + MISC_OFF);
+    const int tid = threadIdx.x, lane = tid & 63, wave = __builtin_amdgcn_readfirstlane(tid >> 6);
+    const int G = gridDim.x; const int bx = blockIdx.x; const int vcu = (G % 8 == 0) ? (bx % 8) * (G / 8) + bx / 8 : bx;
+    unsigned char* ws = args.ws;
+    unsigned* ctl = (unsigned*)(ws + WS_CTL);
+    for (int u = tid; u < (LDS_BYTES - LDSCTL_OFF) / 4; u += NWAVES * 64) ((LAS unsigned*)(lds + LDSCTL_OFF))[u] = 0u;
+    __syncthreads();
+    XcdBarrier bar; bar.bar = ctl + CW_BAR; bar.x = 0; bar.st = nullptr;
+    if (MK_N_LAUNCHES == 1) bar = xcd_barrier_post(ctl + CW_BAR, MISC + 8);
+    const int lo = args.ph_lo, hi = args.ph_hi;
+#define IN(k) (lo <= (k) && (k) < hi)
+#define BOTH(k) (IN(k) && IN((k) + 1))
+#define RPT(k, ...) do { { __VA_ARGS__ } if constexpr (REP[k] > 1) { __VA_ARGS__ } } while (0);
+#define GRID_BAR() do { if (MK_N_LAUNCHES == 1) xcd_barrier(bar); } while (0)
+    Ctx cx; cx.ws = ws; cx.xp = args.in[0]; cx.xs = args.in[1]; cx.out = args.out; cx.G = G; cx.c = bx;
+    const int gw = vcu * NWAVES + wave, NGW = G * NWAVES;
+
+    if (IN(0)) { RPT(0, p0_body(args, ws, lds, G, bx, tid, lane, wave, gw, NGW);)
         if (BOTH(0)) GRID_BAR();
     }
-    if (IN(1)) { ProbG1a P; P.init(cx); pg8::gemm_phase(lds, P); if (BOTH(1)) GRID_BAR(); }
+    if (IN(1)) { RPT(1, ProbG1a P; P.init(cx); pg8::gemm_phase(lds, P);) if (BOTH(1)) GRID_BAR(); }
     if (IN(2)) { gla_phase(lds, ws, args.in[6], vcu, G); if (BOTH(2)) GRID_BAR(); }
-    if (IN(3)) {
-        { ProbPlain P; P.init(cx, ws + WS_GA, ws + WS_WA, ws + WS_PA, D, D); pg8::gemm_phase(lds, P); }
-        { ProbG1b P; P.init(cx); pg8::gemm_phase(lds, P); }
+    if (IN(3)) { {
+        RPT(3, { ProbPlain P; P.init(cx, ws + WS_GA, ws + WS_WA, ws + WS_PA, D, D); pg8::gemm_phase(lds, P); }
+        { ProbG1b P; P.init(cx); pg8::gemm_phase(lds, P); })
         for (size_t i = ((size_t)bx * 512 + tid) * 2; i < (size_t)LP * 2 * LP; i += (size_t)G * 1024) { const int lp = (int)(i >> 14), kk = (int)(i & 16383), part = kk >> 13, l = kk & 8191;
             const float p0 = (float)((lp * l) & 8191) * (1.f / 8192.f), p1 = (float)((lp * (l + 1)) & 8191) * (1.f / 8192.f); const float sc = 0.011048543456039806f;
             const float v0 = part ? -__builtin_amdgcn_sinf(p0) : __builtin_amdgcn_cosf(p0), v1 = part ? -__builtin_amdgcn_sinf(p1) : __builtin_amdgcn_cosf(p1);
@@ -644,13 +670,14 @@
             const float p0 = (float)((lp * l) & 2047) * (1.f / 2048.f), p1 = (float)((lp * (l + 1)) & 2047) * (1.f / 2048.f); const float sc = 0.022097086912079608f;
             const float v0 = part ? -__builtin_amdgcn_sinf(p0) : __builtin_amdgcn_cosf(p0), v1 = part ? -__builtin_amdgcn_sinf(p1) : __builtin_amdgcn_cosf(p1);
             *(unsigned*)((bf16_t*)(ws + WS_DFTS2) + i) = cvt_pk_bf16(v0 * sc, v1 * sc); }
+        }
         if (BOTH(3)) GRID_BAR();
     }
-    if (IN(4)) { ProbDft1 P; P.init(cx); pg8::gemm_phase(lds, P); if (BOTH(4)) GRID_BAR(); }
-    if (IN(5)) { { ProbDft2 P; P.init(cx, 0); pg8::gemm_phase(lds, P); } { ProbDft2 P; P.init(cx, 1); pg8::gemm_phase(lds, P); } if (BOTH(5)) GRID_BAR(); }
-    if (IN(6)) { ProbPlain P; P.init(cx, ws + WS_BOUT, ws + WS_WB, ws + WS_PB, D, DB); pg8::gemm_phase(lds, P); if (BOTH(6)) GRID_BAR(); }
-    if (IN(7)) { ProbMerge P; P.init(cx); pg8::gemm_phase(lds, P); if (BOTH(7)) GRID_BAR(); }
-    if (IN(8)) { ProbOut P; P.init(cx); pg8::gemm_phase(lds, P); if (BOTH(8)) GRID_BAR(); }
+    if (IN(4)) { RPT(4, ProbDft1 P; P.init(cx); pg8::gemm_phase(lds, P);) if (BOTH(4)) GRID_BAR(); }
+    if (IN(5)) { RPT(5, { ProbDft2 P; P.init(cx, 0); pg8::gemm_phase(lds, P); } { ProbDft2 P; P.init(cx, 1); pg8::gemm_phase(lds, P); }) if (BOTH(5)) GRID_BAR(); }
+    if (IN(6)) { RPT(6, ProbPlain P; P.init(cx, ws + WS_BOUT, ws + WS_WB, ws + WS_PB, D, DB); pg8::gemm_phase(lds, P);) if (BOTH(6)) GRID_BAR(); }
+    if (IN(7)) { RPT(7, ProbMerge P; P.init(cx); pg8::gemm_phase(lds, P);) if (BOTH(7)) GRID_BAR(); }
+    if (IN(8)) { RPT(8, ProbOut P; P.init(cx); pg8::gemm_phase(lds, P);) if (BOTH(8)) GRID_BAR(); }
     if (IN(9)) { for (int m = gw; m < TOK; m += NGW) rms_row<false>(args.out + (size_t)m * D, args.in[10], args.out + (size_t)m * D, lane); }
 #undef IN
 #undef BOTH
```
